# Kernel tuning notes

Hardware: AMD Instinct MI355X
Metric: run time of the kernel (lower is better)

## Reference

```python
import jax
import jax.numpy as jnp
from jax import lax

D_MODEL = 1024
BATCH = 8
SEQ = 2048
DEPTH = 2

N_META = 16
RMS_EPS = 1e-6
LN_EPS = 1e-5
D_A = D_MODEL // 2
D_B = D_MODEL // 2
CONV_A_WIDTH = 31
CONV_B_WIDTH = 3
EVEN_COLS = 2 * D_A + 3 * D_B
HEAD_DIM = 64
N_Q_HEADS = 8
N_KV_HEADS = 2
GQA_GROUP = N_Q_HEADS // N_KV_HEADS
D_ATT = N_Q_HEADS * HEAD_DIM
D_KV = N_KV_HEADS * HEAD_DIM
WINDOW = 128
BLOCK = 128
ROPE_THETA = 10000.0
RWKV_HEAD = 64
D_R = D_MODEL // 2
N_R_HEADS = D_R // RWKV_HEAD
LORA_W = 64
LORA_A = 64
LORA_G = 128
RWKV_GN_EPS = 64e-5
ATT_COLS = D_ATT + 2 * D_KV
RWKV_COLS = 3 * D_R + LORA_W + LORA_A + LORA_G
ODD_COLS = ATT_COLS + RWKV_COLS
D_FF = 2816
FF_CONV_WIDTH = 3
NEG_INF = -1e30


def rms_norm(x, g):
    xf = x.astype(jnp.float32)
    y = xf * lax.rsqrt(jnp.mean(xf * xf, axis=-1, keepdims=True) + RMS_EPS)
    return (y * g.astype(jnp.float32)).astype(x.dtype)


def layer_norm(x, g, b):
    xf = x.astype(jnp.float32)
    mu = jnp.mean(xf, axis=-1, keepdims=True)
    var = jnp.mean(jnp.square(xf - mu), axis=-1, keepdims=True)
    y = (xf - mu) * lax.rsqrt(var + LN_EPS)
    return (y * g.astype(jnp.float32) + b.astype(jnp.float32)).astype(x.dtype)


def causal_dwconv(x, w):
    k_width, ch = w.shape
    return lax.conv_general_dilated(
        x, w[:, None, :].astype(x.dtype), window_strides=(1,),
        padding=[(k_width - 1, 0)], dimension_numbers=('NWC', 'WIO', 'NWC'),
        feature_group_count=ch)


def rope(x, pos):
    half = x.shape[-1] // 2
    inv = ROPE_THETA ** (-jnp.arange(half, dtype=jnp.float32) / half)
    ang = pos.astype(jnp.float32)[:, None] * inv[None, :]
    cos = jnp.cos(ang)[None, :, None, :]
    sin = jnp.sin(ang)[None, :, None, :]
    xf = x.astype(jnp.float32)
    x1, x2 = xf[..., :half], xf[..., half:]
    return jnp.concatenate([x1 * cos - x2 * sin, x2 * cos + x1 * sin], axis=-1).astype(x.dtype)


def conformer_conv_group(a_val, a_gate, conv_w, ln_g, ln_b):
    u = a_val * jax.nn.sigmoid(a_gate)
    u = causal_dwconv(u, conv_w)
    return jax.nn.silu(layer_norm(u, ln_g, ln_b))


def short_conv_group(gate_b, gate_c, x_in, conv_w):
    return gate_b * causal_dwconv(gate_c * x_in, conv_w)


def even_mixer(h, w_in, conv_a, ln_a_g, ln_a_b, conv_b, w_out):
    p = h @ w_in
    a_val, a_gate, g_b, g_c, x_in = jnp.split(
        p, [D_A, 2 * D_A, 2 * D_A + D_B, 2 * D_A + 2 * D_B], axis=-1)
    y = jnp.concatenate([conformer_conv_group(a_val, a_gate, conv_a, ln_a_g, ln_a_b),
                         short_conv_group(g_b, g_c, x_in, conv_b)], axis=-1)
    return y @ w_out


def swa_sink_attention(q, k, v, sinks):
    bsz, t_len = q.shape[:2]
    pad = BLOCK - N_META
    t_pad = t_len + pad
    nb = t_pad // BLOCK
    padt = lambda z: jnp.pad(z, ((0, 0), (pad, 0), (0, 0), (0, 0)))
    qb = padt(q).reshape(bsz, nb, BLOCK, N_KV_HEADS, GQA_GROUP, HEAD_DIM)
    kb = padt(k).reshape(bsz, nb, BLOCK, N_KV_HEADS, HEAD_DIM)
    vb = padt(v).reshape(bsz, nb, BLOCK, N_KV_HEADS, HEAD_DIM)

    def band(z):
        prev = jnp.pad(z, ((0, 0), (1, 0), (0, 0), (0, 0), (0, 0)))[:, :-1]
        return jnp.concatenate([prev, z], axis=2)

    k_band, v_band = band(kb), band(vb)
    k_meta, v_meta = k[:, :N_META], v[:, :N_META]
    scale = HEAD_DIM ** -0.5
    s_band = jnp.einsum('bnqkgd,bnskd->bnkgqs', qb, k_band).astype(jnp.float32) * scale
    s_meta = jnp.einsum('bnqkgd,bmkd->bnkgqm', qb, k_meta).astype(jnp.float32) * scale

    blk0 = jnp.arange(nb)[:, None] * BLOCK
    t_pos = blk0 + jnp.arange(BLOCK)[None, :]
    s_pos = blk0 - BLOCK + jnp.arange(2 * BLOCK)[None, :]
    dist = t_pos[:, :, None] - s_pos[:, None, :]
    band_ok = (s_pos[:, None, :] >= BLOCK) & (dist >= 0) & (dist < WINDOW)
    meta_ok = (pad + jnp.arange(N_META))[None, None, :] <= t_pos[:, :, None]
    s_band = jnp.where(band_ok[None, :, None, None], s_band, NEG_INF)
    s_meta = jnp.where(meta_ok[None, :, None, None], s_meta, NEG_INF)
    s_sink = jnp.broadcast_to(
        sinks.astype(jnp.float32).reshape(1, 1, N_KV_HEADS, GQA_GROUP, 1, 1),
        s_band.shape[:-1] + (1,))
    prob = jax.nn.softmax(jnp.concatenate([s_band, s_meta, s_sink], axis=-1), axis=-1)
    p_band = prob[..., :2 * BLOCK].astype(v.dtype)
    p_meta = prob[..., 2 * BLOCK:2 * BLOCK + N_META].astype(v.dtype)
    out = (jnp.einsum('bnkgqs,bnskd->bnqkgd', p_band, v_band)
           + jnp.einsum('bnkgqm,bmkd->bnqkgd', p_meta, v_meta))
    return out.reshape(bsz, t_pad, D_ATT)[:, pad:]


def wkv7_scan(r, w, k, v, a, b):
    bsz, _, nh, n = r.shape

    def step(s, inp):
        r_t, w_t, k_t, v_t, a_t, b_t = inp
        sa = jnp.einsum('bhij,bhj->bhi', s, a_t)
        s = s * w_t[:, :, None, :] + sa[..., None] * b_t[:, :, None, :] + v_t[..., None] * k_t[:, :, None, :]
        return s, jnp.einsum('bhij,bhj->bhi', s, r_t)

    xs = tuple(jnp.moveaxis(z, 1, 0) for z in (r, w, k, v, a, b))
    s0 = jnp.zeros((bsz, nh, n, n), jnp.float32)
    _, y = lax.scan(step, s0, xs)
    return jnp.moveaxis(y, 0, 1)


def rwkv7_group(pr, mu, w0, w2, a0, a2, g2, k_k, k_a, r_k, lnx_g, lnx_b):
    f32 = jnp.float32
    bsz, t_len, _ = pr.shape
    pr = pr.astype(f32)
    prev = jnp.pad(pr, ((0, 0), (1, 0), (0, 0)))[:, :-1]
    pr = pr + (prev - pr) * mu.astype(f32)
    r, k, v, wd, ad, gd = jnp.split(
        pr, [D_R, 2 * D_R, 3 * D_R, 3 * D_R + LORA_W, 3 * D_R + LORA_W + LORA_A], axis=-1)
    w_log = -jax.nn.softplus(-(w0.astype(f32) + jnp.tanh(wd) @ w2.astype(f32))) - 0.5
    decay = jnp.exp(-jnp.exp(w_log))
    alpha = jax.nn.sigmoid(a0.astype(f32) + ad @ a2.astype(f32))
    g = jax.nn.sigmoid(gd) @ g2.astype(f32)
    heads = lambda z: z.reshape(bsz, t_len, N_R_HEADS, RWKV_HEAD)
    kk = heads(k * k_k.astype(f32))
    kk = kk / jnp.maximum(jnp.sqrt(jnp.sum(kk * kk, axis=-1, keepdims=True)), 1e-12)
    k = k * (1.0 + (alpha - 1.0) * k_a.astype(f32))
    r_h, k_h, v_h, a_h = heads(r), heads(k), heads(v), heads(alpha)
    y = wkv7_scan(r_h, heads(decay), k_h, v_h, -kk, kk * a_h)
    mean = jnp.mean(y, axis=-1, keepdims=True)
    var = jnp.mean(jnp.square(y - mean), axis=-1, keepdims=True)
    y = ((y - mean) * lax.rsqrt(var + RWKV_GN_EPS)).reshape(bsz, t_len, D_R)
    y = y * lnx_g.astype(f32) + lnx_b.astype(f32)
    bonus = jnp.sum(r_h * k_h * r_k.astype(f32), axis=-1, keepdims=True) * v_h
    y = y + bonus.reshape(bsz, t_len, D_R)
    return y * g


def odd_mixer(h, w_in, sinks, mu, w0, w2, a0, a2, g2, k_k, k_a, r_k, lnx_g, lnx_b, w_out):
    bsz, t_len, _ = h.shape
    p = h @ w_in
    q = p[..., :D_ATT].reshape(bsz, t_len, N_Q_HEADS, HEAD_DIM)
    k = p[..., D_ATT:D_ATT + D_KV].reshape(bsz, t_len, N_KV_HEADS, HEAD_DIM)
    v = p[..., D_ATT + D_KV:ATT_COLS].reshape(bsz, t_len, N_KV_HEADS, HEAD_DIM)
    pos = jnp.arange(t_len)
    y_att = swa_sink_attention(rope(q, pos), rope(k, pos), v, sinks)
    y_rwkv = rwkv7_group(p[..., ATT_COLS:], mu, w0, w2, a0, a2, g2, k_k, k_a, r_k, lnx_g, lnx_b)
    y = jnp.concatenate([y_att.astype(h.dtype), y_rwkv.astype(h.dtype)], axis=-1)
    return y @ w_out


def conv_glu(h, w_up, conv_w, conv_b, w_down):
    u = h @ w_up
    gate, val = u[..., :D_FF], u[..., D_FF:]
    gate = causal_dwconv(gate, conv_w) + conv_b.astype(h.dtype)
    return (jax.nn.silu(gate) * val) @ w_down


def setup_inputs(seed: int = 0) -> dict:
    key = jax.random.key(seed)
    ks = iter(jax.random.split(key, 32))
    f32 = jnp.float32
    nrm = lambda shape, s: jax.random.normal(next(ks), shape, f32) * s
    uni = lambda shape, lo, hi: jax.random.uniform(next(ks), shape, f32, lo, hi)
    ne = (DEPTH + 1) // 2
    no = DEPTH // 2
    return {
        'x': nrm((BATCH, SEQ, D_MODEL), 1.0),
        'meta_tokens': nrm((N_META, D_MODEL), 1.0),
        'norm_mix': 1.0 + nrm((DEPTH, D_MODEL), 0.02),
        'norm_ffn': 1.0 + nrm((DEPTH, D_MODEL), 0.02),
        'norm_final': 1.0 + nrm((D_MODEL,), 0.02),
        'ev_w_in': nrm((ne, D_MODEL, EVEN_COLS), D_MODEL ** -0.5),
        'ev_conv_a': nrm((ne, CONV_A_WIDTH, D_A), CONV_A_WIDTH ** -0.5),
        'ev_ln_a_g': 1.0 + nrm((ne, D_A), 0.02),
        'ev_ln_a_b': nrm((ne, D_A), 0.02),
        'ev_conv_b': nrm((ne, CONV_B_WIDTH, D_B), CONV_B_WIDTH ** -0.5),
        'ev_w_out': nrm((ne, D_A + D_B, D_MODEL), (D_A + D_B) ** -0.5),
        'od_w_in': nrm((no, D_MODEL, ODD_COLS), D_MODEL ** -0.5),
        'od_sinks': nrm((no, N_Q_HEADS), 0.5),
        'od_mu': uni((no, RWKV_COLS), 0.0, 1.0),
        'od_w0': uni((no, D_R), -6.0, -1.0),
        'od_w2': nrm((no, LORA_W, D_R), 0.1),
        'od_a0': nrm((no, D_R), 0.1),
        'od_a2': nrm((no, LORA_A, D_R), 0.1),
        'od_g2': nrm((no, LORA_G, D_R), LORA_G ** -0.5),
        'od_k_k': 0.85 + nrm((no, D_R), 0.02),
        'od_k_a': 1.0 + nrm((no, D_R), 0.02),
        'od_r_k': nrm((no, N_R_HEADS, RWKV_HEAD), 0.1),
        'od_lnx_g': 1.0 + nrm((no, D_R), 0.02),
        'od_lnx_b': nrm((no, D_R), 0.02),
        'od_w_out': nrm((no, D_ATT + D_R, D_MODEL), (D_ATT + D_R) ** -0.5),
        'ff_w_up': nrm((DEPTH, D_MODEL, 2 * D_FF), D_MODEL ** -0.5),
        'ff_conv': nrm((DEPTH, FF_CONV_WIDTH, D_FF), FF_CONV_WIDTH ** -0.5),
        'ff_conv_b': nrm((DEPTH, D_FF), 0.02),
        'ff_w_down': nrm((DEPTH, D_FF, D_MODEL), D_FF ** -0.5),
    }


def reference(x, meta_tokens, norm_mix, norm_ffn, norm_final,
              ev_w_in, ev_conv_a, ev_ln_a_g, ev_ln_a_b, ev_conv_b, ev_w_out,
              od_w_in, od_sinks, od_mu, od_w0, od_w2, od_a0, od_a2, od_g2,
              od_k_k, od_k_a, od_r_k, od_lnx_g, od_lnx_b, od_w_out,
              ff_w_up, ff_conv, ff_conv_b, ff_w_down):
    bsz = x.shape[0]
    meta = jnp.broadcast_to(meta_tokens[None].astype(x.dtype), (bsz, N_META, D_MODEL))
    h = jnp.concatenate([meta, x], axis=1)
    for i in range(DEPTH):
        hn = rms_norm(h, norm_mix[i])
        j = i // 2
        if i % 2 == 0:
            h = h + even_mixer(hn, ev_w_in[j], ev_conv_a[j], ev_ln_a_g[j], ev_ln_a_b[j],
                               ev_conv_b[j], ev_w_out[j])
        else:
            h = h + odd_mixer(hn, od_w_in[j], od_sinks[j], od_mu[j], od_w0[j], od_w2[j],
                              od_a0[j], od_a2[j], od_g2[j], od_k_k[j], od_k_a[j], od_r_k[j],
                              od_lnx_g[j], od_lnx_b[j], od_w_out[j])
        h = h + conv_glu(rms_norm(h, norm_ffn[i]), ff_w_up[i], ff_conv[i], ff_conv_b[i], ff_w_down[i])
    return rms_norm(h, norm_final)[:, N_META:]
```

## Files before the change

kernel.hip:

```cpp
#include <hip/hip_runtime.h>
#include <hip/hip_cooperative_groups.h>
#include <cstdio>
#include <cstdint>
namespace cg = cooperative_groups;

#ifndef MK_N_LAUNCHES
#define MK_N_LAUNCHES 1
#endif

constexpr int NB = 8, SEQ = 2048, NMETA = 16, TT = SEQ + NMETA, DM = 1024;
constexpr int MR = NB * SEQ;
constexpr int MP = MR + 256;
constexpr int DFF = 2816, FCH = 1408;
constexpr int NIN = 2560;
constexpr int PRW = 1792;

constexpr size_t EO_PART = (size_t)1 << 20, EO_HM = (size_t)89 << 20, EO_EDGE_G = EO_HM + (size_t)MP * DFF * 2, EO_EDGE_V = EO_EDGE_G + (size_t)65 * 2 * DFF * 4, EO_HALO = EO_EDGE_V + (size_t)65 * 2 * DFF * 4;
namespace pg8 {
#define PG8_LAS __attribute__((address_space(3)))
typedef unsigned short bf16_t;
typedef short bf16x8 __attribute__((ext_vector_type(8)));
typedef float f32x4 __attribute__((ext_vector_type(4)));
typedef unsigned u32x4 __attribute__((ext_vector_type(4)));
constexpr int BM = 256, BK = 64, HALF = 128, HTB = HALF * BK * 2  , STAGE_BYTES = 8 * HTB, NXCD = 8, WGM = 8;

__host__ __device__ __forceinline__ int lds_byte(int r, int c) { const int st = (r >> 4) * 2 + (c >> 5), rr = r & 15, cc = c & 31, ob = rr * 64 + cc * 2; return st * 1024 + (ob ^ (((ob >> 9) & 1) << 5)); }
__host__ __device__ __forceinline__ void stage_rc(int b, int& R, int& C) { const int st = b / 1024, sb = b % 1024, swz = sb ^ (((sb >> 9) & 1) << 5); R = (st >> 1) * 16 + swz / 64; C = (st & 1) * 32 + (swz % 64) / 2; }
__host__ __device__ __forceinline__ int perm32(int rho) { const int n = rho >> 4, i = rho & 15; return 8 * (i >> 2) + 4 * n + (i & 3); }

struct Unit { int pm, pn; };
struct Gemm { const bf16_t* A; const bf16_t* Bt; int M, N, K, lda, ldb; };

struct StaticOrder {
    int nM, nN, nwg, G, c;
    __host__ __device__ void init(int M, int N, int G_, int c_) { nM = M / BM; nN = N / BM; nwg = nM * nN; G = G_; c = c_; }
    __host__ __device__ bool next(int i, Unit& u) const {
        const long L = (long)i * G + c; if (L >= nwg) return false;
        int wgid = (int)L; { const int q = nwg / NXCD, r = nwg % NXCD, xcd = wgid % NXCD, off = wgid / NXCD; wgid = (xcd < r ? xcd * (q + 1) : r * (q + 1) + (xcd - r) * q) + off; }
        const int nig = WGM * nN, gid = wgid / nig, fm = gid * WGM, gsz = (nM - fm) < WGM ? (nM - fm) : WGM;
        u.pm = fm + ((wgid % nig) % gsz); u.pn = (wgid % nig) / gsz; return true;
    }
    __device__ __forceinline__ void a_ready(const Unit&) const {}
    __device__ __forceinline__ void done(const Unit&) const {}
};

__device__ __forceinline__ unsigned cvt_pk_bf16(float lo, float hi) { unsigned r; asm volatile("v_cvt_pk_bf16_f32 %0, %1, %2" : "=v"(r) : "v"(lo), "v"(hi)); return r; }
__device__ __forceinline__ u32x4 pack8(const f32x4 a, const f32x4 b) { u32x4 w; w.x = cvt_pk_bf16(a[0], a[1]); w.y = cvt_pk_bf16(a[2], a[3]); w.z = cvt_pk_bf16(b[0], b[1]); w.w = cvt_pk_bf16(b[2], b[3]); return w; }
__device__ __forceinline__ float sigmoidf_(float x) { return __builtin_amdgcn_rcpf(1.0f + __expf(-x)); }
__device__ __forceinline__ f32x4 sig4(const f32x4 x) { return (f32x4){sigmoidf_(x[0]), sigmoidf_(x[1]), sigmoidf_(x[2]), sigmoidf_(x[3])}; }
__device__ __forceinline__ float row_rstd(const float* part, int row) {
    const f32x4* p = (const f32x4*)(part + (size_t)row * 16); const f32x4 a = p[0], b = p[1], c = p[2], d = p[3];
    const float s = ((a[0] + a[1]) + (a[2] + a[3])) + ((b[0] + b[1]) + (b[2] + b[3])) + ((c[0] + c[1]) + (c[2] + c[3])) + ((d[0] + d[1]) + (d[2] + d[3]));
    return rsqrtf(s * (1.0f / 1024.0f) + 1e-6f);
}
__device__ __forceinline__ int tpos_of_row(int row) { return row < MR ? (NMETA + (row & (SEQ - 1))) : (row < MR + NMETA ? row - MR : 0); }

struct EpiIn0 {
    static constexpr bool PERM = true, AFTER_DRAIN = false;
    bf16_t* U; bf16_t* WC; bf16_t* GB; const float* part;
    __device__ __forceinline__ void operator()(const f32x4 (&acc)[2][2][4][2], const Unit& u, int wr, int wc, int fr, int fq) const {
        const int row0 = u.pm * BM + wr * 64 + fr;
#pragma unroll
        for (int ai = 0; ai < 2; ++ai)
#pragma unroll
            for (int m = 0; m < 4; ++m) {
                const int row = row0 + ai * HALF + m * 16; const float rs = row_rstd(part, row);
                if (u.pn < 8) {
                    bf16_t* dst = (u.pn < 4 ? U : WC) + (size_t)row * 512 + (u.pn & 3) * 128 + wc * 32 + 8 * fq;
                    const f32x4 a0 = acc[ai][0][m][0] * rs, a1 = acc[ai][0][m][1] * rs, b0 = acc[ai][1][m][0] * rs, b1 = acc[ai][1][m][1] * rs;
                    f32x4 o0, o1;
                    if (u.pn < 4) { o0 = a0 * sig4(b0); o1 = a1 * sig4(b1); } else { o0 = a0 * b0; o1 = a1 * b1; }
                    *(u32x4*)dst = pack8(o0, o1);
                } else {
#pragma unroll
                    for (int bj = 0; bj < 2; ++bj) { bf16_t* dst = GB + (size_t)row * 512 + (u.pn - 8) * 256 + bj * HALF + wc * 32 + 8 * fq;
                        *(u32x4*)dst = pack8(acc[ai][bj][m][0] * rs, acc[ai][bj][m][1] * rs); }
                }
            }
    }
};
struct EpiRes {
    static constexpr bool PERM = true, AFTER_DRAIN = false;
    const float* base; float* out; float* hmeta; bf16_t* Abuf; float* part; int mode;
    __device__ __forceinline__ void operator()(const f32x4 (&acc)[2][2][4][2], const Unit& u, int wr, int wc, int fr, int fq) const {
        const float* bp = u.pm < 64 ? base + (size_t)u.pm * BM * DM : hmeta; float* op = u.pm < 64 ? out + (size_t)u.pm * BM * DM : hmeta;
#pragma unroll
        for (int ai = 0; ai < 2; ++ai)
#pragma unroll
            for (int m = 0; m < 4; ++m) {
                const int lr = wr * 64 + fr + ai * HALF + m * 16, row = u.pm * BM + lr; float ss = 0.f;
#pragma unroll
                for (int bj = 0; bj < 2; ++bj) { const int col = u.pn * BM + bj * HALF + wc * 32 + 8 * fq;
                    f32x4 h0 = *(const f32x4*)(bp + (size_t)lr * DM + col), h1 = *(const f32x4*)(bp + (size_t)lr * DM + col + 4);
                    h0 += acc[ai][bj][m][0]; h1 += acc[ai][bj][m][1];
                    *(f32x4*)(op + (size_t)lr * DM + col) = h0; *(f32x4*)(op + (size_t)lr * DM + col + 4) = h1;
                    if (mode) { ss += (h0[0] * h0[0] + h0[1] * h0[1]) + (h0[2] * h0[2] + h0[3] * h0[3]) + (h1[0] * h1[0] + h1[1] * h1[1]) + (h1[2] * h1[2] + h1[3] * h1[3]);
                        *(u32x4*)(Abuf + (size_t)row * DM + col) = pack8(h0, h1); } }
                if (mode) { ss += __shfl_xor(ss, 16); ss += __shfl_xor(ss, 32); if (fq == 0) part[(size_t)row * 16 + u.pn * 4 + wc] = ss; }
            }
    }
};
__device__ __forceinline__ float dpp_ror1(float x) { return __builtin_bit_cast(float, __builtin_amdgcn_update_dpp(0, __builtin_bit_cast(int, x), 0x121, 0xF, 0xF, false)); }
__device__ __forceinline__ float dpp_ror2(float x) { return __builtin_bit_cast(float, __builtin_amdgcn_update_dpp(0, __builtin_bit_cast(int, x), 0x122, 0xF, 0xF, false)); }
__device__ __forceinline__ f32x4 ror1_4(const f32x4 v) { return (f32x4){dpp_ror1(v[0]), dpp_ror1(v[1]), dpp_ror1(v[2]), dpp_ror1(v[3])}; }
__device__ __forceinline__ f32x4 ror2_4(const f32x4 v) { return (f32x4){dpp_ror2(v[0]), dpp_ror2(v[1]), dpp_ror2(v[2]), dpp_ror2(v[3])}; }
__device__ __forceinline__ f32x4 silu4(const f32x4 z) { return z * sig4(z); }
struct EpiUpConv {
    static constexpr bool PERM = true, AFTER_DRAIN = false;
    unsigned char* ws; const float* cw; const float* cb;
    __device__ __forceinline__ void operator()(const f32x4 (&acc)[2][2][4][2], const Unit& u, int wr, int wc, int fr, int fq) const {
        bf16_t* HM = (bf16_t*)(ws + EO_HM); float* EDGE_G = (float*)(ws + EO_EDGE_G); float* EDGE_V = (float*)(ws + EO_EDGE_V); float* HALO = (float*)(ws + EO_HALO); const float* part = (const float*)(ws + EO_PART);
        const int c0 = u.pn * 128 + wc * 32 + 8 * fq, row0 = u.pm * BM + wr * 64 + fr;
        PG8_LAS f32x4* X = (PG8_LAS f32x4*)131072;
        if (fr >= 14) {
#pragma unroll
            for (int ai = 0; ai < 2; ++ai) { const float rs = row_rstd(part, row0 + ai * HALF + 48); const int sidx = ((((2 * ai + wr) * 2 + (fr - 14)) * 4 + wc) * 4 + fq) * 2; X[sidx] = acc[ai][0][3][0] * rs; X[sidx + 1] = acc[ai][0][3][1] * rs;
                if (ai == 1 && u.pm < 64 && wr == 1) { float* hp = HALO + ((size_t)(u.pm * 2 + (fr - 14))) * 2816 + c0; *(f32x4*)hp = acc[1][0][3][0] * rs; *(f32x4*)(hp + 4) = acc[1][0][3][1] * rs; } }
            if (u.pm == 64 && wr == 0) { const float rs = row_rstd(part, row0); float* hp = HALO + ((size_t)(64 * 2 + (fr - 14))) * 2816 + c0; *(f32x4*)hp = acc[0][0][0][0] * rs; *(f32x4*)(hp + 4) = acc[0][0][0][1] * rs; }
        }
        asm volatile("s_waitcnt lgkmcnt(0)\n\ts_barrier" ::: "memory");
        const f32x4 w0a = *(const f32x4*)(cw + c0), w0b = *(const f32x4*)(cw + c0 + 4), w1a = *(const f32x4*)(cw + 2816 + c0), w1b = *(const f32x4*)(cw + 2816 + c0 + 4),
                    w2a = *(const f32x4*)(cw + 5632 + c0), w2b = *(const f32x4*)(cw + 5632 + c0 + 4), bba = *(const f32x4*)(cb + c0), bbb = *(const f32x4*)(cb + c0 + 4);
#pragma unroll
        for (int ai = 0; ai < 2; ++ai) {
            const int sg = 2 * ai + wr;
            f32x4 x15a = (f32x4){0.f, 0.f, 0.f, 0.f}, x15b = x15a, x14a = x15a, x14b = x15a;
            if (sg > 0 && fr < 2) { const int b15 = ((((sg - 1) * 2 + 1) * 4 + wc) * 4 + fq) * 2, b14 = ((((sg - 1) * 2 + 0) * 4 + wc) * 4 + fq) * 2; x15a = X[b15]; x15b = X[b15 + 1]; x14a = X[b14]; x14b = X[b14 + 1]; }
            f32x4 q1a = x15a, q1b = x15b, q2a = x14a, q2b = x14b;
#pragma unroll
            for (int m = 0; m < 4; ++m) {
                const int row = row0 + ai * HALF + m * 16; const float rs = row_rstd(part, row);
                const f32x4 ga = acc[ai][0][m][0] * rs, gb = acc[ai][0][m][1] * rs;
                const f32x4 r1a = ror1_4(ga), r1b = ror1_4(gb), r2a = ror2_4(ga), r2b = ror2_4(gb);
                f32x4 p1a = r1a, p1b = r1b, p2a = r2a, p2b = r2b;
                if (m > 0) { if (fr < 1) { p1a = q1a; p1b = q1b; } if (fr < 2) { p2a = q2a; p2b = q2b; } }
                else { if (fr == 0) { p1a = x15a; p1b = x15b; p2a = x14a; p2b = x14b; } else if (fr == 1) { p2a = x15a; p2b = x15b; } }
                q1a = r1a; q1b = r1b; q2a = r2a; q2b = r2b;
                const f32x4 va = acc[ai][1][m][0] * rs, vb = acc[ai][1][m][1] * rs;
                if (sg == 0 && m == 0 && fr < 2) {
                    float* eg = EDGE_G + ((size_t)(u.pm * 2 + fr)) * 2816 + c0; float* ev = EDGE_V + ((size_t)(u.pm * 2 + fr)) * 2816 + c0;
                    *(f32x4*)eg = ga; *(f32x4*)(eg + 4) = gb; *(f32x4*)ev = va; *(f32x4*)(ev + 4) = vb;
                } else {
                    const f32x4 za = w0a * p2a + w1a * p1a + w2a * ga + bba, zb = w0b * p2b + w1b * p1b + w2b * gb + bbb;
                    *(u32x4*)(HM + (size_t)row * 2816 + c0) = pack8(silu4(za) * va, silu4(zb) * vb);
                }
                asm volatile("" ::: "memory");
            }
        }
    }
};
struct EpiIn1 {
    static constexpr bool PERM = true, AFTER_DRAIN = false;
    bf16_t* Q; bf16_t* KB; bf16_t* VB; bf16_t* PR; const float* part; const float* ropec; const float* ropes;
    __device__ __forceinline__ void operator()(const f32x4 (&acc)[2][2][4][2], const Unit& u, int wr, int wc, int fr, int fq) const {
        const int row0 = u.pm * BM + wr * 64 + fr;
#pragma unroll
        for (int ai = 0; ai < 2; ++ai)
#pragma unroll
            for (int m = 0; m < 4; ++m) {
                const int row = row0 + ai * HALF + m * 16; const float rs = row_rstd(part, row);
                if (u.pn >= 3) {
#pragma unroll
                    for (int bj = 0; bj < 2; ++bj) *(u32x4*)(PR + (size_t)row * PRW + (u.pn - 3) * 256 + bj * HALF + wc * 32 + 8 * fq) = pack8(acc[ai][bj][m][0] * rs, acc[ai][bj][m][1] * rs);
                } else {
                    const f32x4 a0 = acc[ai][0][m][0] * rs, a1 = acc[ai][0][m][1] * rs, b0 = acc[ai][1][m][0] * rs, b1 = acc[ai][1][m][1] * rs;
                    if (u.pn == 2 && wc >= 2) {
                        bf16_t* dst = VB + (size_t)row * 128 + (wc - 2) * 64 + 8 * fq;
                        *(u32x4*)dst = pack8(a0, a1); *(u32x4*)(dst + 32) = pack8(b0, b1);
                    } else {
                        const int t = tpos_of_row(row);
                        const f32x4 c0 = *(const f32x4*)(ropec + t * 32 + 8 * fq), c1 = *(const f32x4*)(ropec + t * 32 + 8 * fq + 4);
                        const f32x4 s0 = *(const f32x4*)(ropes + t * 32 + 8 * fq), s1 = *(const f32x4*)(ropes + t * 32 + 8 * fq + 4);
                        const f32x4 x0 = a0 * c0 - b0 * s0, x1 = a1 * c1 - b1 * s1, y0 = b0 * c0 + a0 * s0, y1 = b1 * c1 + a1 * s1;
                        bf16_t* dst = (u.pn == 2) ? KB + (size_t)row * 128 + wc * 64 + 8 * fq : Q + (size_t)row * 512 + (u.pn * 4 + wc) * 64 + 8 * fq;
                        *(u32x4*)dst = pack8(x0, x1); *(u32x4*)(dst + 32) = pack8(y0, y1);
                    }
                }
            }
    }
};

template <class Epi, class Sched, bool ALIGN_EPI = false, bool SP2 = false, int CK = 0, int CLDA = 0, int CLDB = 0>
__device__ __forceinline__ void gemm_phase(PG8_LAS unsigned char* lds, const Gemm g, const Sched& S, const Epi& E, const int tid_in) {
    int tid_ = tid_in; asm volatile("" : "+v"(tid_));
    const int tid = tid_, wid = __builtin_amdgcn_readfirstlane(tid >> 6), lane = tid & 63, wr = wid >> 2, wc = wid & 3, fr = lane & 15, fq = lane >> 4;
    const int K = CK ? CK : g.K, nt = K / BK; const int lda_ = CLDA ? CLDA : g.lda, ldb_ = CLDB ? CLDB : g.ldb;
    unsigned voffA[2], voffB[2];
#pragma unroll
    for (int i = 0; i < 2; ++i) { int R, C; stage_rc(tid * 16 + i * 8192, R, C); const int Rb = Epi::PERM ? ((R & ~31) + perm32(R & 31)) : R;
        voffA[i] = (unsigned)(R * lda_ + C) * 2u; voffB[i] = (unsigned)(Rb * ldb_ + C) * 2u; }
    const size_t kstep = (size_t)(BK * 2);
    const size_t hstepA = (size_t)HALF * lda_ * 2, hstepB = (size_t)HALF * ldb_ * 2;
    const size_t tstepA = 2 * hstepA, tstepB = 2 * hstepB;
    const unsigned ldsw = (unsigned)wid * 1024u;
    const int aoff = lds_byte(wr * 64 + fr, fq * 8), boff = lds_byte(wc * 32 + fr, fq * 8);
#define PG8_SA(b, h) (((b) * 2 + (h)) * HTB)
#define PG8_SB(b, h) ((4 + (b) * 2 + (h)) * HTB)
#define PG8_STAGE(bufoff, gbase, voff) do { _Pragma("unroll") for (int _i = 0; _i < 2; ++_i) \
        __builtin_amdgcn_global_load_lds((const unsigned*)((const char*)(gbase) + (voff)[_i]), (PG8_LAS unsigned*)(lds + (bufoff) + ldsw + _i * 8192), 16, 0, 0); } while (0)
#define PG8_LDA(dst, b, h) do { _Pragma("unroll") for (int m = 0; m < 4; ++m) _Pragma("unroll") for (int k = 0; k < 2; ++k) dst[m][k] = *(const PG8_LAS bf16x8*)(lds + PG8_SA(b, h) + aoff + m * 2048 + k * 1024); } while (0)
#define PG8_LDB(dst, b, h) do { _Pragma("unroll") for (int n = 0; n < 2; ++n) _Pragma("unroll") for (int k = 0; k < 2; ++k) dst[n][k] = *(const PG8_LAS bf16x8*)(lds + PG8_SB(b, h) + boff + n * 2048 + k * 1024); } while (0)
#define PG8_MMA(ai, bj, At, Bt) do { __builtin_amdgcn_s_setprio(1); _Pragma("unroll") for (int m = 0; m < 4; ++m) _Pragma("unroll") for (int n = 0; n < 2; ++n) _Pragma("unroll") for (int k = 0; k < 2; ++k) \
        acc[ai][bj][m][n] = __builtin_amdgcn_mfma_f32_16x16x32_bf16(Bt[n][k], At[m][k], acc[ai][bj][m][n], 0, 0, 0); __builtin_amdgcn_s_setprio(0); } while (0)
#define PG8_WAIT_V(n) asm volatile("s_waitcnt vmcnt(" #n ")" ::: "memory")
#define PG8_WAIT_L(n) asm volatile("s_waitcnt lgkmcnt(" #n ")" ::: "memory")
#define PG8_BAR __builtin_amdgcn_s_barrier()
#define PG8_SCHED __builtin_amdgcn_sched_barrier(0)
    Unit cur, nxt; int ui = 0;
    if (!S.next(0, cur)) return;
    f32x4 acc[2][2][4][2];
#pragma unroll
    for (int a = 0; a < 2; ++a)
#pragma unroll
        for (int b = 0; b < 2; ++b)
#pragma unroll
            for (int m = 0; m < 4; ++m)
#pragma unroll
                for (int n = 0; n < 2; ++n) acc[a][b][m][n] = (f32x4){0.f, 0.f, 0.f, 0.f};
    bf16x8 At[4][2], B0[2][2], B1[2][2];
    const char* cA = (const char*)g.A + (size_t)cur.pm * tstepA; const char* cB = (const char*)g.Bt + (size_t)cur.pn * tstepB;
    S.a_ready(cur);
    if constexpr (SP2) {
        PG8_STAGE(PG8_SB(0, 0), cB, voffB); PG8_STAGE(PG8_SB(0, 1), cB + hstepB, voffB); PG8_STAGE(PG8_SA(0, 0), cA, voffA); PG8_STAGE(PG8_SA(0, 1), cA + hstepA, voffA);
        if (wr == 1) PG8_BAR;
        PG8_WAIT_V(2); PG8_BAR;
        PG8_STAGE(PG8_SB(1, 0), cB + kstep, voffB); PG8_STAGE(PG8_SA(1, 0), cA + kstep, voffA); PG8_STAGE(PG8_SB(1, 1), cB + hstepB + kstep, voffB);
        PG8_WAIT_V(6); PG8_BAR;
    } else {
        PG8_STAGE(PG8_SB(0, 0), cB, voffB); PG8_STAGE(PG8_SA(0, 0), cA, voffA); PG8_STAGE(PG8_SB(0, 1), cB + hstepB, voffB); PG8_STAGE(PG8_SA(0, 1), cA + hstepA, voffA);
        if (wr == 1) PG8_BAR;
        PG8_WAIT_V(4); PG8_BAR;
        PG8_STAGE(PG8_SB(1, 0), cB + kstep, voffB); PG8_STAGE(PG8_SA(1, 0), cA + kstep, voffA); PG8_STAGE(PG8_SB(1, 1), cB + hstepB + kstep, voffB);
        PG8_WAIT_V(6); PG8_BAR;
    }
    for (;;) {
        const bool has_next = S.next(ui + 1, nxt);
        const char* nA = has_next ? (const char*)g.A + (size_t)nxt.pm * tstepA : cA; const char* nB = has_next ? (const char*)g.Bt + (size_t)nxt.pn * tstepB : cB;
        for (int t = 0; t < nt; t += 2) {
            const bool last = (t == nt - 2);
            const char* a1 = cA + (size_t)(t + 1) * kstep;
            const char* a2 = last ? nA : cA + (size_t)(t + 2) * kstep; const char* b2 = last ? nB : cB + (size_t)(t + 2) * kstep;
            const char* a3 = a2 + kstep; const char* b3 = b2 + kstep;
            if (last && has_next) S.a_ready(nxt);
            if constexpr (SP2) {
            PG8_LDB(B0, 0, 0); PG8_LDB(B1, 0, 1); PG8_SCHED; PG8_LDA(At, 0, 0); PG8_STAGE(PG8_SA(1, 1), a1 + hstepA, voffA);
            PG8_WAIT_V(8); PG8_WAIT_L(0); PG8_BAR; PG8_MMA(0, 0, At, B0); PG8_MMA(0, 1, At, B1); PG8_BAR; PG8_SCHED;
            PG8_LDA(At, 0, 1); PG8_STAGE(PG8_SB(0, 0), b2, voffB); PG8_STAGE(PG8_SB(0, 1), b2 + hstepB, voffB); PG8_STAGE(PG8_SA(0, 0), a2, voffA);
            PG8_WAIT_V(8); PG8_WAIT_L(0); PG8_BAR; PG8_MMA(1, 0, At, B0); PG8_MMA(1, 1, At, B1); PG8_BAR; PG8_SCHED;
            PG8_LDB(B0, 1, 0); PG8_LDB(B1, 1, 1); PG8_SCHED; PG8_LDA(At, 1, 0); PG8_STAGE(PG8_SA(0, 1), a2 + hstepA, voffA);
            PG8_WAIT_V(8); PG8_WAIT_L(0); PG8_BAR; PG8_MMA(0, 0, At, B0); PG8_MMA(0, 1, At, B1); PG8_BAR; PG8_SCHED;
            PG8_LDA(At, 1, 1); PG8_STAGE(PG8_SB(1, 0), b3, voffB); PG8_STAGE(PG8_SB(1, 1), b3 + hstepB, voffB); PG8_STAGE(PG8_SA(1, 0), a3, voffA);
            PG8_WAIT_V(8); PG8_WAIT_L(0); PG8_BAR; PG8_MMA(1, 0, At, B0); PG8_MMA(1, 1, At, B1); PG8_BAR; PG8_SCHED;
            } else {
            PG8_LDB(B0, 0, 0); PG8_SCHED; PG8_LDA(At, 0, 0); PG8_STAGE(PG8_SA(1, 1), a1 + hstepA, voffA);
            PG8_WAIT_L(8); PG8_BAR; PG8_WAIT_L(0); PG8_MMA(0, 0, At, B0); PG8_BAR; PG8_SCHED;
            PG8_LDB(B1, 0, 1); PG8_STAGE(PG8_SB(0, 0), b2, voffB);
            PG8_BAR; PG8_WAIT_L(0); PG8_MMA(0, 1, At, B1); PG8_BAR;
            PG8_LDA(At, 0, 1); PG8_STAGE(PG8_SA(0, 0), a2, voffA);
            PG8_BAR; PG8_WAIT_L(0); PG8_MMA(1, 0, At, B0); PG8_BAR; PG8_SCHED;
            PG8_STAGE(PG8_SB(0, 1), b2 + hstepB, voffB);
            PG8_WAIT_V(6); PG8_BAR; PG8_MMA(1, 1, At, B1); PG8_BAR;
            PG8_LDB(B0, 1, 0); PG8_SCHED; PG8_LDA(At, 1, 0); PG8_STAGE(PG8_SA(0, 1), a2 + hstepA, voffA);
            PG8_WAIT_L(8); PG8_BAR; PG8_WAIT_L(0); PG8_MMA(0, 0, At, B0); PG8_BAR; PG8_SCHED;
            PG8_LDB(B1, 1, 1); PG8_STAGE(PG8_SB(1, 0), b3, voffB);
            PG8_BAR; PG8_WAIT_L(0); PG8_MMA(0, 1, At, B1); PG8_BAR;
            PG8_LDA(At, 1, 1); PG8_STAGE(PG8_SA(1, 0), a3, voffA);
            PG8_BAR; PG8_WAIT_L(0); PG8_MMA(1, 0, At, B0); PG8_BAR; PG8_SCHED;
            PG8_STAGE(PG8_SB(1, 1), b3 + hstepB, voffB);
            PG8_WAIT_V(6); PG8_BAR; PG8_MMA(1, 1, At, B1); PG8_BAR;
            }
        }
        if constexpr (ALIGN_EPI) { if (wr == 0) PG8_BAR; }
        if constexpr (!Epi::AFTER_DRAIN) { E(acc, cur, wr, wc, fr, fq); S.done(cur); }
        if (!has_next) break;
#pragma unroll
        for (int a = 0; a < 2; ++a)
#pragma unroll
            for (int b = 0; b < 2; ++b)
#pragma unroll
                for (int m = 0; m < 4; ++m)
#pragma unroll
                    for (int n = 0; n < 2; ++n) acc[a][b][m][n] = (f32x4){0.f, 0.f, 0.f, 0.f};
        cur = nxt; cA = nA; cB = nB; ++ui;
        if constexpr (ALIGN_EPI) { if (wr == 1) PG8_BAR; }
    }
    PG8_WAIT_V(0);
    if constexpr (!ALIGN_EPI) { if (wr == 0) PG8_BAR; }
    PG8_BAR;
    if constexpr (Epi::AFTER_DRAIN) { E.fused(acc, cur, wr, wc, fr, fq, lds, wid, lane); S.done(cur); }
#undef PG8_SA
#undef PG8_SB
#undef PG8_STAGE
#undef PG8_LDA
#undef PG8_LDB
#undef PG8_MMA
#undef PG8_WAIT_V
#undef PG8_WAIT_L
#undef PG8_BAR
#undef PG8_SCHED
}
}

constexpr int NWAVES = 8, NTHR = 512;
constexpr int LDS_BYTES = 147456;
#define GAS __attribute__((address_space(1)))
#define LAS __attribute__((address_space(3)))
typedef unsigned short bf16;
typedef unsigned v4u __attribute__((ext_vector_type(4)));
typedef unsigned v2u __attribute__((ext_vector_type(2)));
typedef float f32x4 __attribute__((ext_vector_type(4)));
typedef float f32x2 __attribute__((ext_vector_type(2)));
typedef float f32x16 __attribute__((ext_vector_type(16)));
typedef short bf16x8 __attribute__((ext_vector_type(8)));
typedef short s16x4 __attribute__((ext_vector_type(4)));

constexpr size_t MiB = 1u << 20;
constexpr size_t WS_CTL = 0;
constexpr size_t WS_PART = 1 * MiB;
constexpr size_t WS_ROPE = 3 * MiB;
constexpr size_t WS_HMETA = 4 * MiB;
constexpr size_t WS_LORA = 5 * MiB;
constexpr size_t WS_W = 6 * MiB;
constexpr size_t W_IN0 = WS_W, W_OUT0 = W_IN0 + (size_t)NIN * DM * 2, W_UP0 = W_OUT0 + (size_t)DM * DM * 2, W_DN0 = W_UP0 + (size_t)2 * DFF * DM * 2,
                 W_IN1 = W_DN0 + (size_t)DM * DFF * 2, W_OUT1 = W_IN1 + (size_t)NIN * DM * 2, W_UP1 = W_OUT1 + (size_t)DM * DM * 2, W_DN1 = W_UP1 + (size_t)2 * DFF * DM * 2,
                 W_END = W_DN1 + (size_t)DM * DFF * 2;
constexpr size_t WS_A = 56 * MiB;
constexpr size_t WS_R = 89 * MiB;
static_assert(W_END <= WS_A && WS_A + (size_t)MP * DM * 2 <= WS_R, "ws map");
constexpr size_t R_U = WS_R, R_WC = R_U + (size_t)MP * 512 * 2, R_GB = R_WC + (size_t)MP * 512 * 2, R_Y0 = R_GB + (size_t)MP * 512 * 2;
constexpr size_t R_HM = WS_R, R_EDGE_G = R_HM + (size_t)MP * DFF * 2, R_EDGE_V = R_EDGE_G + (size_t)65 * 2 * DFF * 4, R_HALO = R_EDGE_V + (size_t)65 * 2 * DFF * 4, R_FFN_END = R_HALO + (size_t)65 * 2 * DFF * 4;
constexpr size_t R_Q = WS_R, R_KB = R_Q + (size_t)MP * 512 * 2, R_VB = R_KB + (size_t)MP * 128 * 2, R_PR = R_VB + (size_t)MP * 128 * 2, R_Y1 = R_PR + (size_t)MP * PRW * 2, R_L1_END = R_Y1 + (size_t)MP * DM * 2;
constexpr size_t WS_END = 256 * MiB;
static_assert(EO_PART == WS_PART && EO_HM == R_HM && EO_EDGE_G == R_EDGE_G && EO_EDGE_V == R_EDGE_V && EO_HALO == R_HALO, "epilogue offsets");
static_assert(R_FFN_END <= WS_END && R_L1_END <= WS_END && R_Y0 + (size_t)MP * DM * 2 <= WS_END, "ws map 2");

#define LDS_WAIT() asm volatile("s_waitcnt lgkmcnt(0)" ::: "memory")
__device__ __forceinline__ unsigned f2bf(float f) { unsigned u = __builtin_bit_cast(unsigned, f); return (u + 0x7fffu + ((u >> 16) & 1u)) >> 16; }
__device__ __forceinline__ unsigned pk2(float lo, float hi) { return f2bf(lo) | (f2bf(hi) << 16); }
__device__ __forceinline__ float bf2f(unsigned short v) { return __builtin_bit_cast(float, (unsigned)v << 16); }
__device__ __forceinline__ float bflo(unsigned w) { return __builtin_bit_cast(float, w << 16); }
__device__ __forceinline__ float bfhi(unsigned w) { return __builtin_bit_cast(float, w & 0xffff0000u); }
__device__ __forceinline__ float sigm(float x) { return __builtin_amdgcn_rcpf(1.0f + __expf(-x)); }
__device__ __forceinline__ float dppf(float x, int ctrl_sel) {
    const int v = __builtin_bit_cast(int, x); int r;
    if (ctrl_sel == 0) r = __builtin_amdgcn_update_dpp(v, v, 0xB1, 0xF, 0xF, false);
    else if (ctrl_sel == 1) r = __builtin_amdgcn_update_dpp(v, v, 0x4E, 0xF, 0xF, false);
    else if (ctrl_sel == 2) r = __builtin_amdgcn_update_dpp(v, v, 0x141, 0xF, 0xF, false);
    else r = __builtin_amdgcn_update_dpp(v, v, 0x140, 0xF, 0xF, false);
    return __builtin_bit_cast(float, r);
}
__device__ __forceinline__ float sum16(float x) { x += dppf(x, 0); x += dppf(x, 1); x += dppf(x, 2); x += dppf(x, 3); return x; }

__device__ __forceinline__ void sum16x2(float& x0, float& x1) {
    asm volatile("s_nop 1\n\t"
        "v_add_f32_dpp %0, %0, %0 quad_perm:[1,0,3,2] row_mask:0xf bank_mask:0xf\n\t"
        "v_add_f32_dpp %1, %1, %1 quad_perm:[1,0,3,2] row_mask:0xf bank_mask:0xf\n\t"
        "s_nop 0\n\t"
        "v_add_f32_dpp %0, %0, %0 quad_perm:[2,3,0,1] row_mask:0xf bank_mask:0xf\n\t"
        "v_add_f32_dpp %1, %1, %1 quad_perm:[2,3,0,1] row_mask:0xf bank_mask:0xf\n\t"
        "s_nop 0\n\t"
        "v_add_f32_dpp %0, %0, %0 row_half_mirror row_mask:0xf bank_mask:0xf\n\t"
        "v_add_f32_dpp %1, %1, %1 row_half_mirror row_mask:0xf bank_mask:0xf\n\t"
        "s_nop 0\n\t"
        "v_add_f32_dpp %0, %0, %0 row_mirror row_mask:0xf bank_mask:0xf\n\t"
        "v_add_f32_dpp %1, %1, %1 row_mirror row_mask:0xf bank_mask:0xf\n\t"
        "s_nop 1"
        : "+v"(x0), "+v"(x1));
}
__device__ __forceinline__ float sum32(float x) { x = sum16(x); x += __shfl_xor(x, 16); return x; }
__device__ __forceinline__ float wave_sum(float v) {
#pragma unroll
    for (int o = 1; o < 64; o <<= 1) v += __shfl_xor(v, o);
    return v;
}
__device__ __forceinline__ int row_of(int b, int t) { return t >= NMETA ? b * SEQ + (t - NMETA) : MR + t; }


#define XB_TMO      128
#define XB_XCNT(j)  (256  + 64 * (j))
#define XB_XSUB(j)  (1280 + 64 * (j))
#define XB_XGEN(j)  (2304 + 64 * (j))
#define XB_TOP      3328
#define XB_TOPGEN   3392
#define XCD_BAR_WORDS 3456
#define XB_SPIN_CAP (1u << 18)
constexpr int LDSCTL_OFF = 147328, MISC_OFF = LDSCTL_OFF;
__device__ __forceinline__ unsigned xb_ld(unsigned* p)              { return __hip_atomic_load(p, __ATOMIC_RELAXED, __HIP_MEMORY_SCOPE_AGENT); }
__device__ __forceinline__ unsigned xb_add(unsigned* p, unsigned v) { return __hip_atomic_fetch_add(p, v, __ATOMIC_RELAXED, __HIP_MEMORY_SCOPE_AGENT); }
__device__ __forceinline__ unsigned xb_xcc_id() { return (unsigned)__builtin_amdgcn_s_getreg((3 << 11) | 20) & 0xFu; }
#define XB_SPIN(cond, bar) do { unsigned _sp = 0; while (cond) { __builtin_amdgcn_s_sleep(1); \
    if ((++_sp & 255u) == 0u) { if (xb_ld(&(bar)[XB_TMO])) break; if (_sp > XB_SPIN_CAP) { atomicAdd(&(bar)[XB_TMO], 1u); break; } } } } while (0)
__device__ __forceinline__ void xcd_barrier_complete(unsigned* bar, unsigned x, unsigned& nloc, unsigned& nx) {
    const unsigned G = gridDim.x * gridDim.y * gridDim.z;
    unsigned sum, cnt, mine, sp = 0u;
    for (;;) {
        sum = 0u; cnt = 0u; mine = 0u;
#pragma unroll
        for (unsigned j = 0; j < 16; ++j) { const unsigned c = xb_ld(&bar[XB_XCNT(j)]); sum += c; cnt += (c > 0u) ? 1u : 0u; mine = (j == x) ? c : mine; }
        if (sum == G) break;
        __builtin_amdgcn_s_sleep(1);
        if ((++sp & 255u) == 0u) { if (xb_ld(&bar[XB_TMO])) break; if (sp > XB_SPIN_CAP) { atomicAdd(&bar[XB_TMO], 1u); break; } }
    }
    nloc = mine > 0u ? mine : 1u; nx = cnt > 0u ? cnt : 1u;
}
__device__ __forceinline__ void xcd_barrier(unsigned* bar, volatile LAS unsigned* st, bool t0) {
    asm volatile("s_waitcnt vmcnt(0)" ::: "memory");
    __syncthreads();
    if (t0) {
        const unsigned x = xb_xcc_id();
        __builtin_amdgcn_s_waitcnt(0);
        unsigned nloc = st[0], nx = st[1];
        if (nloc == 0u) { xcd_barrier_complete(bar, x, nloc, nx); st[0] = nloc; st[1] = nx; }
        const unsigned old = xb_add(&bar[XB_XSUB(x)], 1u);
        const unsigned gen = old / nloc;
        if (old + 1u == (gen + 1u) * nloc) {
            __builtin_amdgcn_fence(__ATOMIC_RELEASE, "agent");
            asm volatile("s_waitcnt vmcnt(0)" ::: "memory");
            const unsigned og = xb_add(&bar[XB_TOP], 1u);
            const unsigned tg = og / nx;
            if (og + 1u == (tg + 1u) * nx) xb_add(&bar[XB_TOPGEN], 1u);
            else XB_SPIN(xb_ld(&bar[XB_TOPGEN]) == tg, bar);
            __builtin_amdgcn_fence(__ATOMIC_ACQUIRE, "agent");
            xb_add(&bar[XB_XGEN(x)], 1u);
            asm volatile("s_waitcnt vmcnt(0)" ::: "memory");
        } else {
            XB_SPIN(xb_ld(&bar[XB_XGEN(x)]) == gen, bar);
            __builtin_amdgcn_fence(__ATOMIC_ACQUIRE, "agent");
            asm volatile("s_waitcnt vmcnt(0)" ::: "memory");
        }
    }
    __syncthreads();
}

struct Args { const float* in[29]; float* out; unsigned char* ws; int ph_lo, ph_hi; };
typedef const __attribute__((address_space(4))) Args CArgs;

struct Frame {
    LAS unsigned char* lds; int tid, lane, wave, G, wg;
    float* out; unsigned char* ws;
};

__device__ __forceinline__ int colmap(int kind, int d) {
    if (kind == 0) return d;
    const int tile = d >> 8, bj = (d >> 7) & 1, cc = d & 127;
    if (kind == 1) {
        if (tile < 4) return (bj ? 512 : 0) + 128 * tile + cc;
        if (tile < 8) return (bj ? 2048 : 1536) + 128 * (tile - 4) + cc;
        return 1024 + (d - 2048);
    }
    if (kind == 2) return (bj ? DFF : 0) + 128 * tile + cc;
    const int w = cc >> 5, dd = cc & 31;
    if (tile < 2) return 64 * (4 * tile + w) + 32 * bj + dd;
    if (tile == 2) return (w < 2 ? 512 + 64 * w : 640 + 64 * (w - 2)) + 32 * bj + dd;
    return d;
}
__device__ __forceinline__ void p0_transpose_item(const float* W, int K, int N, bf16* WT, const float* gvec, int kind, LAS float* scr, int item, int nblk, int lane) {
    const int kb = item / nblk, db = item % nblk, k0 = 64 * kb, d0 = 32 * db, n0 = colmap(kind, d0);
#pragma unroll 8
    for (int i = 0; i < 32; ++i) { const int kk = 2 * i + (lane >> 5); float v = W[(size_t)(k0 + kk) * N + n0 + (lane & 31)]; if (gvec) v *= gvec[k0 + kk]; scr[kk * 33 + (lane & 31)] = v; }
    LDS_WAIT(); asm volatile("" ::: "memory");
    const int c = lane & 7;
#pragma unroll
    for (int j = 0; j < 4; ++j) { const int n = (lane >> 3) + 8 * j; const LAS float* s = scr + (8 * c) * 33 + n;
        v4u o; o.x = pk2(s[0 * 33], s[1 * 33]); o.y = pk2(s[2 * 33], s[3 * 33]); o.z = pk2(s[4 * 33], s[5 * 33]); o.w = pk2(s[6 * 33], s[7 * 33]);
        *(GAS v4u*)(WT + (size_t)(d0 + n) * K + k0 + 8 * c) = o; }
    LDS_WAIT(); asm volatile("" ::: "memory");
}
__device__ __forceinline__ void p0_job(Frame& F, LAS float* scr, int gw, int NGW, int& base, const float* W, int K, int N, size_t dst, const float* g, int kind) {
    const int nblk = N / 32, nitems = (K / 64) * nblk;
    int it = gw - (base % NGW); if (it < 0) it += NGW;
    for (; it < nitems; it += NGW) p0_transpose_item(W, K, N, (bf16*)(F.ws + dst), g, kind, scr, it, nblk, F.lane);
    base += nitems;
}
__device__ __forceinline__ void p0_prologue(Frame& F, CArgs& A) {
    LAS float* scr = (LAS float*)(F.lds + F.wave * 16384);
    const int gw = F.wg * NWAVES + F.wave, NGW = F.G * NWAVES, lane = F.lane;
    unsigned char* ws = F.ws;
    const float* norm_mix = A.in[2]; const float* norm_ffn = A.in[3];
    int base = 0;
    p0_job(F, scr, gw, NGW, base, A.in[5], DM, NIN, W_IN0, norm_mix, 1);
    p0_job(F, scr, gw, NGW, base, A.in[10], DM, DM, W_OUT0, nullptr, 0);
    p0_job(F, scr, gw, NGW, base, A.in[25], DM, 2 * DFF, W_UP0, norm_ffn, 2);
    p0_job(F, scr, gw, NGW, base, A.in[28], DFF, DM, W_DN0, nullptr, 0);
    p0_job(F, scr, gw, NGW, base, A.in[11], DM, NIN, W_IN1, norm_mix + DM, 3);
    p0_job(F, scr, gw, NGW, base, A.in[24], DM, DM, W_OUT1, nullptr, 0);
    p0_job(F, scr, gw, NGW, base, A.in[25] + (size_t)DM * 2 * DFF, DM, 2 * DFF, W_UP1, norm_ffn + DM, 2);
    p0_job(F, scr, gw, NGW, base, A.in[28] + (size_t)DFF * DM, DFF, DM, W_DN1, nullptr, 0);
    p0_job(F, scr, gw, NGW, base, A.in[15], 64, 512, WS_LORA, nullptr, 0);
    p0_job(F, scr, gw, NGW, base, A.in[17], 64, 512, WS_LORA + 512 * 64 * 2, nullptr, 0);
    p0_job(F, scr, gw, NGW, base, A.in[18], 128, 512, WS_LORA + 2 * 512 * 64 * 2, nullptr, 0);
    const float* x = A.in[0]; const float* meta = A.in[1];
    bf16* A0 = (bf16*)(ws + WS_A); float* part = (float*)(ws + WS_PART); float* hmeta = (float*)(ws + WS_HMETA);
    for (int row = gw; row < MP; row += NGW) {
        float* pp = part + (size_t)row * 16;
        if (row < MR + NMETA) {
            const float* src = row < MR ? x + (size_t)row * DM : meta + (size_t)(row - MR) * DM;
            float ss = 0.f;
#pragma unroll
            for (int j = 0; j < 4; ++j) { const f32x4 v = *(const GAS f32x4*)(src + j * 256 + lane * 4); ss += (v[0] * v[0] + v[1] * v[1]) + (v[2] * v[2] + v[3] * v[3]);
                v2u o; o.x = pk2(v[0], v[1]); o.y = pk2(v[2], v[3]); *(GAS v2u*)(A0 + (size_t)row * DM + j * 256 + lane * 4) = o;
                if (row >= MR) *(GAS f32x4*)(hmeta + (size_t)(row - MR) * DM + j * 256 + lane * 4) = v; }
            ss = wave_sum(ss);
            if (lane < 16) pp[lane] = lane == 0 ? ss : 0.f;
        } else {
            if (lane < 16) pp[lane] = 0.f;
#pragma unroll
            for (int j = 0; j < 4; ++j) { float zf; asm volatile("v_mov_b32 %0, 0" : "=v"(zf)); *(GAS f32x4*)(hmeta + (size_t)(row - MR) * DM + j * 256 + lane * 4) = (f32x4){zf, zf, zf, zf}; }
        }
    }
    float* rc = (float*)(ws + WS_ROPE); float* rsn = rc + TT * 32;
    for (int i = gw * 64 + lane; i < TT * 32; i += NGW * 64) {
        const int t = i >> 5, d = i & 31;
        const float inv = exp2f(-(float)d * (13.287712379549449f / 32.0f));
        const float ang = (float)t * inv;
        const float rev = ang * 0.15915494309189535f; const float a = (rev - floorf(rev)) * 6.283185307179586f;
        rc[i] = __cosf(a); rsn[i] = __sinf(a);
    }
}

__device__ __forceinline__ void conv0_phase(Frame& F, CArgs& A) {
    const bf16* U = (const bf16*)(F.ws + R_U); const bf16* WC = (const bf16*)(F.ws + R_WC); const bf16* GB = (const bf16*)(F.ws + R_GB); bf16* Y0 = (bf16*)(F.ws + R_Y0);
    const float* conv_a = A.in[6]; const float* ln_g = A.in[7]; const float* ln_b = A.in[8]; const float* conv_b = A.in[9];
    const int half = F.tid >> 8, ht = F.tid & 255, c0 = 2 * ht;
    LAS float* tile = (LAS float*)(F.lds + half * 40960);
    LAS float* stats = (LAS float*)(F.lds + half * 40960 + 32768);
    float wa[31][2];
#pragma unroll
    for (int j = 0; j < 31; ++j) { const f32x2 w = *(const f32x2*)(conv_a + j * 512 + c0); wa[j][0] = w.x; wa[j][1] = w.y; }
    float wb[3][2];
#pragma unroll
    for (int j = 0; j < 3; ++j) { const f32x2 w = *(const f32x2*)(conv_b + j * 512 + c0); wb[j][0] = w.x; wb[j][1] = w.y; }
    const f32x2 lg = *(const f32x2*)(ln_g + c0), lb = *(const f32x2*)(ln_b + c0);
    const int NU = NB * 128 + 1;
    const int nhu = 2 * F.G;
    for (int u0 = 0; u0 < NU; u0 += nhu) {
        const int u = u0 + F.wg * 2 + half; const bool act = u < NU;
        int b = 0, t0 = 0; if (act) { if (u == NB * 128) { b = 0; t0 = 0; } else { b = u >> 7; t0 = 16 + 16 * (u & 127); } }
        if (act) {
            unsigned uin[46];
#pragma unroll
            for (int i = 0; i < 46; ++i) { const int t = t0 - 30 + i; uin[i] = t >= 0 ? *(const unsigned*)(U + (size_t)row_of(b, t) * 512 + c0) : 0u; }
#pragma unroll
            for (int o = 0; o < 16; ++o) { float a0 = 0.f, a1 = 0.f;
#pragma unroll
                for (int j = 0; j < 31; ++j) { a0 += wa[j][0] * bflo(uin[o + j]); a1 += wa[j][1] * bfhi(uin[o + j]); }
                *(LAS f32x2*)(tile + o * 512 + c0) = (f32x2){a0, a1}; }
        }
        __syncthreads();
        if (act) {
            const int tok = ht >> 4, q = ht & 15; float s = 0.f, ss = 0.f;
#pragma unroll
            for (int i = 0; i < 8; ++i) { const f32x4 v = *(const LAS f32x4*)(tile + tok * 512 + i * 64 + q * 4); s += (v[0] + v[1]) + (v[2] + v[3]); ss += (v[0] * v[0] + v[1] * v[1]) + (v[2] * v[2] + v[3] * v[3]); }
            s = sum16(s); ss = sum16(ss);
            if (q == 0) { const float mu = s * (1.f / 512.f); float var = ss * (1.f / 512.f) - mu * mu; var = var < 0.f ? 0.f : var; stats[tok * 2] = mu; stats[tok * 2 + 1] = rsqrtf(var + 1e-5f); }
        }
        __syncthreads();
        if (act) {
            unsigned win[18];
#pragma unroll
            for (int i = 0; i < 18; ++i) { const int t = t0 - 2 + i; win[i] = t >= 0 ? *(const unsigned*)(WC + (size_t)row_of(b, t) * 512 + c0) : 0u; }
#pragma unroll
            for (int o = 0; o < 16; ++o) {
                const int row = row_of(b, t0 + o);
                const f32x2 v = *(const LAS f32x2*)(tile + o * 512 + c0); const float mu = stats[o * 2], rs = stats[o * 2 + 1];
                float y0 = (v.x - mu) * rs * lg.x + lb.x, y1 = (v.y - mu) * rs * lg.y + lb.y; y0 *= sigm(y0); y1 *= sigm(y1);
                *(unsigned*)(Y0 + (size_t)row * DM + c0) = pk2(y0, y1);
                float z0 = 0.f, z1 = 0.f;
#pragma unroll
                for (int j = 0; j < 3; ++j) { z0 += wb[j][0] * bflo(win[o + j]); z1 += wb[j][1] * bfhi(win[o + j]); }
                const unsigned gbv = *(const unsigned*)(GB + (size_t)row * 512 + c0);
                *(unsigned*)(Y0 + (size_t)row * DM + 512 + c0) = pk2(z0 * bflo(gbv), z1 * bfhi(gbv));
            }
        }
        __syncthreads();
    }
}

__device__ __forceinline__ void ffn_fix_phase(Frame& F, CArgs& A, int layer) {
    bf16* HM = (bf16*)(F.ws + R_HM); const float* EG = (const float*)(F.ws + R_EDGE_G); const float* EV = (const float*)(F.ws + R_EDGE_V); const float* HL = (const float*)(F.ws + R_HALO);
    const float* cw = A.in[26] + (size_t)layer * 3 * DFF; const float* cb = A.in[27] + (size_t)layer * DFF;
    const int NIT = 65 * 2 * (DFF / 4);
    for (int it = F.wg * NTHR + F.tid; it < NIT; it += F.G * NTHR) {
        const int c = (it % (DFF / 4)) * 4, pl = it / (DFF / 4), pm = pl >> 1, lr = pl & 1;
        const f32x4 g0 = *(const f32x4*)(EG + (size_t)(pm * 2 + lr) * DFF + c), v = *(const f32x4*)(EV + (size_t)(pm * 2 + lr) * DFF + c);
        f32x4 a254 = (f32x4){0.f, 0.f, 0.f, 0.f}, a255 = a254;
        if (pm < 64) { const int src = (pm & 7) == 0 ? 64 : pm - 1; a254 = *(const f32x4*)(HL + (size_t)(src * 2 + 0) * DFF + c); a255 = *(const f32x4*)(HL + (size_t)(src * 2 + 1) * DFF + c); }
        const f32x4 g1 = lr == 0 ? a255 : *(const f32x4*)(EG + (size_t)(pm * 2) * DFF + c), g2 = lr == 0 ? a254 : a255;
        const f32x4 z = *(const f32x4*)(cw + c) * g2 + *(const f32x4*)(cw + DFF + c) * g1 + *(const f32x4*)(cw + 2 * DFF + c) * g0 + *(const f32x4*)(cb + c);
        const f32x4 o = z * (f32x4){sigm(z[0]), sigm(z[1]), sigm(z[2]), sigm(z[3])} * v;
        v2u ov; ov.x = pk2(o[0], o[1]); ov.y = pk2(o[2], o[3]);
        *(v2u*)(HM + (size_t)(pm * 256 + lr) * DFF + c) = ov;
    }
}

__device__ __forceinline__ int crow(int r, int hi) { return (r & 3) + 8 * (r >> 2) + 4 * hi; }
constexpr int ATT_KS = 72, ATT_VS = 232, ATT_K_BYTES = 224 * ATT_KS * 2;
__device__ __forceinline__ void attn_unit(Frame& F, const float* sinks, int b, int kvh, int qb) {
    const bf16* Q = (const bf16*)(F.ws + R_Q); const bf16* KB = (const bf16*)(F.ws + R_KB); const bf16* VB = (const bf16*)(F.ws + R_VB); bf16* Y1 = (bf16*)(F.ws + R_Y1);
    LAS bf16* Ks = (LAS bf16*)F.lds; LAS bf16* Vt = (LAS bf16*)(F.lds + ATT_K_BYTES);
    const int tid = F.tid, lane = F.lane, wave = F.wave, g = wave >> 1, half = wave & 1, qh = kvh * 4 + g, qi = lane & 31, hi = lane >> 5;
    const bool meta = qb < 0; const int q0 = meta ? 0 : 64 * qb;
#pragma unroll
    for (int i = 0; i < 4; ++i) {
        const int id = tid + 512 * i, key = id >> 3, ch = id & 7;
        if (key < 224) {
            int row = -1;
            if (key < 192) { const int sp = q0 - 128 + key; if (!meta && sp >= 0) row = b * SEQ + sp; }
            else if (key < 208) row = MR + (key - 192);
            v4u kv = (v4u){0u, 0u, 0u, 0u}, vv = (v4u){0u, 0u, 0u, 0u};
            if (row >= 0) { kv = *(const v4u*)(KB + (size_t)row * 128 + kvh * 64 + ch * 8); vv = *(const v4u*)(VB + (size_t)row * 128 + kvh * 64 + ch * 8); }
            *(LAS v4u*)(Ks + key * ATT_KS + ch * 8) = kv;
#pragma unroll
            for (int e = 0; e < 4; ++e) { Vt[(ch * 8 + 2 * e) * ATT_VS + key] = (bf16)(vv[e] & 0xffffu); Vt[(ch * 8 + 2 * e + 1) * ATT_VS + key] = (bf16)(vv[e] >> 16); }
        }
    }
    __syncthreads();
    int qrow; if (meta) { const int m = 32 * half + qi; qrow = MR + (m < NMETA ? m : NMETA - 1); } else qrow = b * SEQ + q0 + 32 * half + qi;
    bf16x8 qr[4];
#pragma unroll
    for (int k4 = 0; k4 < 4; ++k4) qr[k4] = *(const bf16x8*)(Q + (size_t)qrow * 512 + qh * 64 + 16 * k4 + 8 * hi);
    f32x16 sc[6];
#pragma unroll
    for (int i = 0; i < 6; ++i) {
        const int t = i < 5 ? half + i : 6;
        f32x16 a = (f32x16){0.f,0.f,0.f,0.f,0.f,0.f,0.f,0.f,0.f,0.f,0.f,0.f,0.f,0.f,0.f,0.f};
#pragma unroll
        for (int k4 = 0; k4 < 4; ++k4) { const bf16x8 kf = *(const LAS bf16x8*)(Ks + (32 * t + qi) * ATT_KS + 16 * k4 + 8 * hi); a = __builtin_amdgcn_mfma_f32_32x32x16_bf16(kf, qr[k4], a, 0, 0, 0); }
        sc[i] = a;
    }
    const float sink = sinks[qh]; float mx = sink;
    const int mq = 32 * half + qi;
#pragma unroll
    for (int i = 0; i < 6; ++i)
#pragma unroll
        for (int r = 0; r < 16; ++r) {
            const int kr = crow(r, hi); bool ok;
            if (i < 5) { const int dist = 128 - 32 * i + qi - kr; const int sp = q0 - 128 + 32 * (half + i) + kr; ok = !meta && dist >= 0 && dist < 128 && sp >= 0; }
            else ok = kr < NMETA && (!meta || kr <= mq);
            const float v = ok ? sc[i][r] * 0.125f : -1e30f; sc[i][r] = v; mx = fmaxf(mx, v);
        }
    mx = fmaxf(mx, __shfl_xor(mx, 32));
    float ls = 0.f;
#pragma unroll
    for (int i = 0; i < 6; ++i)
#pragma unroll
        for (int r = 0; r < 16; ++r) { const float p = __expf(sc[i][r] - mx); sc[i][r] = p; ls += p; }
    ls += __shfl_xor(ls, 32); ls += __expf(sink - mx);
    const float inv = 1.0f / ls;
    f32x16 o[2];
    o[0] = (f32x16){0.f,0.f,0.f,0.f,0.f,0.f,0.f,0.f,0.f,0.f,0.f,0.f,0.f,0.f,0.f,0.f}; o[1] = o[0];
#pragma unroll
    for (int i = 0; i < 6; ++i) {
        const int t = i < 5 ? half + i : 6;
#pragma unroll
        for (int s2 = 0; s2 < 2; ++s2) {
            v4u pw; pw.x = pg8::cvt_pk_bf16(sc[i][8 * s2 + 0], sc[i][8 * s2 + 1]); pw.y = pg8::cvt_pk_bf16(sc[i][8 * s2 + 2], sc[i][8 * s2 + 3]);
            pw.z = pg8::cvt_pk_bf16(sc[i][8 * s2 + 4], sc[i][8 * s2 + 5]); pw.w = pg8::cvt_pk_bf16(sc[i][8 * s2 + 6], sc[i][8 * s2 + 7]);
            const bf16x8 pa = __builtin_bit_cast(bf16x8, pw);
#pragma unroll
            for (int dt = 0; dt < 2; ++dt) {
                const LAS bf16* vp = Vt + (dt * 32 + qi) * ATT_VS + 32 * t + 16 * s2 + 4 * hi;
                const v2u lo = *(const LAS v2u*)vp, hh = *(const LAS v2u*)(vp + 8);
                const v4u vw = (v4u){lo.x, lo.y, hh.x, hh.y};
                o[dt] = __builtin_amdgcn_mfma_f32_32x32x16_bf16(pa, __builtin_bit_cast(bf16x8, vw), o[dt], 0, 0, 0);
            }
        }
    }
#pragma unroll
    for (int r = 0; r < 16; ++r) {
        const int qq = crow(r, hi); const float iv = __shfl(inv, qq);
        int orow; bool ok = true;
        if (meta) { const int m = 32 * half + qq; ok = m < NMETA; orow = MR + m; } else orow = b * SEQ + q0 + 32 * half + qq;
        if (ok) {
            Y1[(size_t)orow * DM + qh * 64 + qi] = (bf16)f2bf(o[0][r] * iv);
            Y1[(size_t)orow * DM + qh * 64 + 32 + qi] = (bf16)f2bf(o[1][r] * iv);
        }
    }
    __syncthreads();
}

constexpr int IMG_PT = 0, IMG_BK = 4096, IMG_VT = 8192, IMG_QT = 10240, IMG_W16 = 11264, IMG_BYTES = 11520;
constexpr int NBLK = 129, NBLK_H1 = 65;
constexpr size_t WS_IMG = 203 * MiB;
constexpr size_t WS_G = WS_A, WS_RK = WS_A + 17 * MiB, WS_ZS = WS_A + 18 * MiB;
static_assert(WS_IMG >= R_L1_END && WS_IMG + (size_t)64 * NBLK_H1 * IMG_BYTES <= WS_END, "image region");
constexpr int P_PRL = 0, P_XR = 15616, P_XK = P_XR + 4096, P_XV = P_XK + 4096, P_TW = P_XV + 4096, P_XA = P_TW + 2304, P_SG = P_XA + 2304,
              P_LW = P_SG + 4352, P_LA = P_LW + 4096, P_LG = P_LA + 4096, P_FW = P_LG + 4096, P_FK = P_FW + 4096, P_FA = P_FK + 4096, P_FB = P_FA + 4096,
              P_WC = P_FB + 4096, P_E1 = P_WC + 4096, P_E2 = P_E1 + 4608, P_ATF = P_E2 + 4608, P_RTF = P_ATF + 4096, P_M = P_RTF + 4096, P_T = P_M + 4224, P_PTF = P_T + 1088,
              P_QF = P_PTF + 4096, P_IMG = P_QF + 1088, P_END = P_IMG + IMG_BYTES;
static_assert(P_END <= 131072 && (P_IMG % 16) == 0 && (P_E1 % 16) == 0 && (P_E2 % 16) == 0, "prep lds map");
constexpr int PRS = 456;
__device__ __forceinline__ float wsum64(float x) { x = sum16(x); x += __shfl_xor(x, 16); x += __shfl_xor(x, 32); return x; }

__device__ __forceinline__ void rwkv_prep_phase(Frame& F, CArgs& A, int nbase, int cnt) {
    const bf16* PR = (const bf16*)(F.ws + R_PR);
    const bf16* w2t = (const bf16*)(F.ws + WS_LORA); const bf16* a2t = w2t + 512 * 64; const bf16* g2t = a2t + 512 * 64;
    const int tid = F.tid, lane = F.lane, wave = F.wave;
    LAS unsigned char* L = F.lds;
    LAS bf16* PRL = (LAS bf16*)(L + P_PRL);
    LAS float* XR = (LAS float*)(L + P_XR); LAS float* XK = (LAS float*)(L + P_XK); LAS float* XV = (LAS float*)(L + P_XV);
    LAS bf16* TW = (LAS bf16*)(L + P_TW); LAS bf16* XA = (LAS bf16*)(L + P_XA); LAS bf16* SG = (LAS bf16*)(L + P_SG);
    LAS float* LW = (LAS float*)(L + P_LW); LAS float* LA = (LAS float*)(L + P_LA); LAS float* LG = (LAS float*)(L + P_LG);
    LAS float* FW = (LAS float*)(L + P_FW); LAS float* FK = (LAS float*)(L + P_FK); LAS float* FA = (LAS float*)(L + P_FA); LAS float* FB = (LAS float*)(L + P_FB);
    LAS float* WC = (LAS float*)(L + P_WC); LAS bf16* E1 = (LAS bf16*)(L + P_E1); LAS bf16* E2 = (LAS bf16*)(L + P_E2);
    LAS float* ATF = (LAS float*)(L + P_ATF); LAS float* RTF = (LAS float*)(L + P_RTF); LAS float* M = (LAS float*)(L + P_M); LAS float* T = (LAS float*)(L + P_T);
    LAS float* PTF = (LAS float*)(L + P_PTF); LAS float* QF = (LAS float*)(L + P_QF);
    LAS bf16* I_PT = (LAS bf16*)(L + P_IMG + IMG_PT); LAS bf16* I_BK = (LAS bf16*)(L + P_IMG + IMG_BK); LAS bf16* I_VT = (LAS bf16*)(L + P_IMG + IMG_VT);
    LAS bf16* I_QT = (LAS bf16*)(L + P_IMG + IMG_QT); LAS float* I_W16 = (LAS float*)(L + P_IMG + IMG_W16);
    const int nunits = 64 * cnt;
    if (F.wg >= nunits) return;
    int ld_pr[2], ld_pc[2]; bool ld_ok[2];
#pragma unroll
    for (int i = 0; i < 2; ++i) { const int q = tid + 512 * i; ld_ok[i] = q < 952; ld_pr[i] = ld_ok[i] ? q / 56 : 0; ld_pc[i] = ld_ok[i] ? q % 56 : 0; }
#define PP_LOAD(id_, dst) do { const int ch_ = (id_) & 63, n_ = nbase + ((id_) >> 6), b_ = ch_ >> 3, h_ = ch_ & 7; \
        _Pragma("unroll") for (int i_ = 0; i_ < 2; ++i_) { const int pr = ld_pr[i_], pc = ld_pc[i_]; \
            const int col = pc < 8 ? 64 * h_ + 8 * pc : pc < 16 ? 512 + 64 * h_ + 8 * (pc - 8) : pc < 24 ? 1024 + 64 * h_ + 8 * (pc - 16) : 1536 + 8 * (pc - 24); \
            int gr = n_ == 0 ? MR + pr - 1 : n_ == 1 ? (pr == 0 ? MR + NMETA - 1 : b_ * SEQ + pr - 1) : b_ * SEQ + 16 * (n_ - 1) - 1 + pr; \
            const bool zero_ = (n_ == 0 && pr == 0); if (zero_) gr = MR; \
            v4u v_ = *(const v4u*)(PR + (size_t)gr * PRW + col); if (zero_) v_ = (v4u){0u, 0u, 0u, 0u}; dst[i_] = v_; } } while (0)
    v4u pf[2];
    PP_LOAD(F.wg, pf);
    int cur_chain = -1;
    float c_mu[14]; bf16x8 c_bfr[4]; f32x2 c_w0 = (f32x2){0.f, 0.f}, c_a0 = c_w0, c_kk = c_w0, c_ka = c_w0, c_rk = c_w0;
#pragma unroll
    for (int i = 0; i < 14; ++i) c_mu[i] = 0.f;
#pragma unroll
    for (int i = 0; i < 4; ++i) c_bfr[i] = (bf16x8){0, 0, 0, 0, 0, 0, 0, 0};
    const int tt = tid >> 5, jp = tid & 31, j0 = 2 * jp;
#pragma unroll 1
    for (int id = F.wg; id < nunits; id += F.G) {
    const int chain = id & 63, n = nbase + (id >> 6);
    const int b = chain >> 3, h = chain & 7, ch0 = 64 * h + j0;
    if (chain != cur_chain) {
        cur_chain = chain;
        const float* mu = A.in[13];
#pragma unroll
        for (int i = 0; i < 14; ++i) { const int c = (tid & 31) + 32 * i; const int gcol = c < 64 ? 64 * h + c : c < 128 ? 512 + 64 * h + (c - 64) : c < 192 ? 1024 + 64 * h + (c - 128) : 1536 + (c - 192); c_mu[i] = mu[gcol]; }
        { const int nb = wave & 3, grp = wave >> 2, ar = lane & 15, ak = 8 * (lane >> 4);
          if (grp == 0) { c_bfr[0] = *(const bf16x8*)(w2t + (size_t)(64 * h + 16 * nb + ar) * 64 + ak); c_bfr[1] = *(const bf16x8*)(w2t + (size_t)(64 * h + 16 * nb + ar) * 64 + 32 + ak);
                          c_bfr[2] = *(const bf16x8*)(a2t + (size_t)(64 * h + 16 * nb + ar) * 64 + ak); c_bfr[3] = *(const bf16x8*)(a2t + (size_t)(64 * h + 16 * nb + ar) * 64 + 32 + ak); }
          else {
#pragma unroll
              for (int k = 0; k < 4; ++k) c_bfr[k] = *(const bf16x8*)(g2t + (size_t)(64 * h + 16 * nb + ar) * 128 + 32 * k + ak); } }
        c_w0 = *(const f32x2*)(A.in[14] + ch0); c_a0 = *(const f32x2*)(A.in[16] + ch0); c_kk = *(const f32x2*)(A.in[19] + ch0); c_ka = *(const f32x2*)(A.in[20] + ch0); c_rk = *(const f32x2*)(A.in[21] + ch0);
    }
    const int r0 = n == 0 ? MR : b * SEQ + 16 * (n - 1);
#pragma unroll
    for (int i = 0; i < 2; ++i) if (ld_ok[i]) *(LAS v4u*)(PRL + ld_pr[i] * PRS + 8 * ld_pc[i]) = pf[i];
    if (id + F.G < nunits) PP_LOAD(id + F.G, pf);
    __syncthreads();
    {
        const int t2 = tid >> 5, l32 = tid & 31;
#pragma unroll
        for (int i = 0; i < 14; ++i) {
            const int c = l32 + 32 * i;
            const float cur = bf2f(PRL[(1 + t2) * PRS + c]), prv = bf2f(PRL[t2 * PRS + c]);
            const float x = cur + (prv - cur) * c_mu[i];
            if (c < 64) XR[t2 * 64 + c] = x; else if (c < 128) XK[t2 * 64 + c - 64] = x; else if (c < 192) XV[t2 * 64 + c - 128] = x;
            else if (c < 256) { const float e = __expf(2.0f * x); TW[t2 * 72 + c - 192] = (bf16)f2bf(1.0f - 2.0f * __builtin_amdgcn_rcpf(e + 1.0f)); }
            else if (c < 320) XA[t2 * 72 + c - 256] = (bf16)f2bf(x); else SG[t2 * 136 + c - 320] = (bf16)f2bf(sigm(x));
        }
    }
    __syncthreads();
    {
        const int nb = wave & 3, grp = wave >> 2, ar = lane & 15, ak = 8 * (lane >> 4);
        pg8::f32x4 d0 = (pg8::f32x4){0.f, 0.f, 0.f, 0.f}, d1 = d0;
        if (grp == 0) {
#pragma unroll
            for (int k = 0; k < 2; ++k) { const bf16x8 af = *(const LAS bf16x8*)(TW + ar * 72 + 32 * k + ak); d0 = __builtin_amdgcn_mfma_f32_16x16x32_bf16(af, c_bfr[k], d0, 0, 0, 0); }
#pragma unroll
            for (int k = 0; k < 2; ++k) { const bf16x8 af = *(const LAS bf16x8*)(XA + ar * 72 + 32 * k + ak); d1 = __builtin_amdgcn_mfma_f32_16x16x32_bf16(af, c_bfr[2 + k], d1, 0, 0, 0); }
#pragma unroll
            for (int r = 0; r < 4; ++r) { LW[(4 * (lane >> 4) + r) * 64 + 16 * nb + ar] = d0[r]; LA[(4 * (lane >> 4) + r) * 64 + 16 * nb + ar] = d1[r]; }
        } else {
#pragma unroll
            for (int k = 0; k < 4; ++k) { const bf16x8 af = *(const LAS bf16x8*)(SG + ar * 136 + 32 * k + ak); d0 = __builtin_amdgcn_mfma_f32_16x16x32_bf16(af, c_bfr[k], d0, 0, 0, 0); }
#pragma unroll
            for (int r = 0; r < 4; ++r) LG[(4 * (lane >> 4) + r) * 64 + 16 * nb + ar] = d0[r];
        }
    }
    __syncthreads();
    {
        const f32x2 lw = *(const LAS f32x2*)(LW + tt * 64 + j0), la = *(const LAS f32x2*)(LA + tt * 64 + j0), lg = *(const LAS f32x2*)(LG + tt * 64 + j0);
        const f32x2 xr = *(const LAS f32x2*)(XR + tt * 64 + j0), xk = *(const LAS f32x2*)(XK + tt * 64 + j0), xv = *(const LAS f32x2*)(XV + tt * 64 + j0);
        const float wd0 = __expf(-0.6065306597126334f * sigm(c_w0.x + lw.x)), wd1 = __expf(-0.6065306597126334f * sigm(c_w0.y + lw.y));
        const float al0 = sigm(c_a0.x + la.x), al1 = sigm(c_a0.y + la.y);
        const float q0 = xk.x * c_kk.x, q1 = xk.y * c_kk.y;
        const float nrm = sum32(q0 * q0 + q1 * q1); const float rn = 1.0f / fmaxf(sqrtf(nrm), 1e-12f);
        const float kk0 = q0 * rn, kk1 = q1 * rn;
        const float kn0 = xk.x * (1.0f + (al0 - 1.0f) * c_ka.x), kn1 = xk.y * (1.0f + (al1 - 1.0f) * c_ka.y);
        const float rkp = sum32(xr.x * kn0 * c_rk.x + xr.y * kn1 * c_rk.y);
        *(LAS f32x2*)(FW + tt * 64 + j0) = (f32x2){wd0, wd1}; *(LAS f32x2*)(FK + tt * 64 + j0) = (f32x2){kn0, kn1};
        *(LAS f32x2*)(FA + tt * 64 + j0) = (f32x2){-kk0, -kk1}; *(LAS f32x2*)(FB + tt * 64 + j0) = (f32x2){kk0 * al0, kk1 * al1};
        I_VT[j0 * 16 + tt] = (bf16)f2bf(xv.x); I_VT[(j0 + 1) * 16 + tt] = (bf16)f2bf(xv.y);
        if (n > 0 || b == 0) {
            *(unsigned*)((bf16*)(F.ws + WS_G) + (size_t)(r0 + tt) * 512 + ch0) = pk2(lg.x, lg.y);
            if (jp == 0) ((float*)(F.ws + WS_RK))[(size_t)(r0 + tt) * 8 + h] = rkp;
        }
    }
    __syncthreads();
    if (tid < 64) { float wc = 1.0f;
#pragma unroll
        for (int s = 0; s < 16; ++s) { wc *= FW[s * 64 + tid]; WC[s * 64 + tid] = wc; } }
    __syncthreads();
    {
        const int s = tt;
#pragma unroll
        for (int e = 0; e < 2; ++e) { const int j = j0 + e;
            const float wp = s > 0 ? WC[(s - 1) * 64 + j] : 1.0f, wcv = WC[s * 64 + j], w16 = WC[15 * 64 + j], iw = 1.0f / wcv;
            const float at = wp * FA[s * 64 + j], rt = wcv * XR[s * 64 + j], bh = FB[s * 64 + j] * iw, kh = FK[s * 64 + j] * iw;
            E1[s * 72 + j] = (bf16)f2bf(bh); E1[(16 + s) * 72 + j] = (bf16)f2bf(kh); E2[s * 72 + j] = (bf16)f2bf(at); E2[(16 + s) * 72 + j] = (bf16)f2bf(rt);
            ATF[s * 64 + j] = at; RTF[s * 64 + j] = rt;
            I_BK[j * 32 + s] = (bf16)f2bf(bh * w16); I_BK[j * 32 + 16 + s] = (bf16)f2bf(kh * w16);
            if (s == 0) { const int jt = j >> 5, jj = j & 31, hi_ = (jj >> 2) & 1, r_ = (jj & 3) + 4 * (jj >> 3); I_W16[hi_ * 32 + jt * 16 + r_] = w16; }
        }
    }
    __syncthreads();
    if (wave == 0) {
        const int m = lane & 31, hh = lane >> 5;
        f32x16 d = (f32x16){0.f,0.f,0.f,0.f,0.f,0.f,0.f,0.f,0.f,0.f,0.f,0.f,0.f,0.f,0.f,0.f};
#pragma unroll
        for (int ks = 0; ks < 4; ++ks) { const bf16x8 af = *(const LAS bf16x8*)(E1 + m * 72 + 16 * ks + 8 * hh), bfv = *(const LAS bf16x8*)(E2 + m * 72 + 16 * ks + 8 * hh); d = __builtin_amdgcn_mfma_f32_32x32x16_bf16(af, bfv, d, 0, 0, 0); }
#pragma unroll
        for (int r = 0; r < 16; ++r) { const int mr = crow(r, hh), nc = m; const int u = mr & 15, s = nc & 15; const bool keep = (nc < 16) ? (u < s) : (u <= s);
            M[mr * 33 + nc] = keep ? d[r] : 0.0f; }
    }
    __syncthreads();
    if (tid < 16) { float t[16];
#pragma unroll
        for (int s = 0; s < 16; ++s) { float acc = (tid == s) ? 1.0f : 0.0f;
#pragma unroll
            for (int u = 0; u < s; ++u) acc += t[u] * M[u * 33 + s];
            t[s] = acc; }
#pragma unroll
        for (int s = 0; s < 16; ++s) T[tid * 17 + s] = t[s]; }
    __syncthreads();
    {
        const int s = tt; float p0 = 0.f, p1 = 0.f;
#pragma unroll
        for (int u = 0; u < 16; ++u) { const float tv = T[u * 17 + s]; const f32x2 av = *(const LAS f32x2*)(ATF + u * 64 + j0); p0 += tv * av.x; p1 += tv * av.y; }
        *(LAS f32x2*)(PTF + s * 64 + j0) = (f32x2){p0, p1}; *(LAS unsigned*)(I_PT + s * 64 + j0) = pk2(p0, p1);
        if (tid < 256) { const int u = tid >> 4, sq = tid & 15; float q = 0.f;
#pragma unroll
            for (int x = 0; x < 16; ++x) q += M[(16 + u) * 33 + x] * T[x * 17 + sq];
            QF[u * 17 + sq] = q; I_QT[sq * 16 + u] = (bf16)f2bf(q); }
    }
    __syncthreads();
    {
        const int s = tt; const f32x2 rv = *(const LAS f32x2*)(RTF + s * 64 + j0); float p0 = rv.x, p1 = rv.y;
#pragma unroll
        for (int u = 0; u < 16; ++u) { const float mv = M[u * 33 + 16 + s]; const f32x2 pv = *(const LAS f32x2*)(PTF + u * 64 + j0); p0 += mv * pv.x; p1 += mv * pv.y; }
        *(LAS unsigned*)(I_PT + (16 + s) * 64 + j0) = pk2(p0, p1);
        if (tid < 256) { const int u = tid >> 4, sq = tid & 15; float q = M[(16 + u) * 33 + 16 + sq];
#pragma unroll
            for (int x = 0; x < 16; ++x) q += QF[u * 17 + x] * M[x * 33 + 16 + sq];
            I_QT[(16 + sq) * 16 + u] = (bf16)f2bf(q); }
    }
    __syncthreads();
    {
        const int nl = n - nbase;
        unsigned char* dst = F.ws + WS_IMG + ((size_t)chain * NBLK_H1 + nl) * IMG_BYTES;
        for (int q = tid; q < IMG_BYTES / 16; q += NTHR) *(v4u*)(dst + q * 16) = *(const LAS v4u*)(L + P_IMG + q * 16);
    }
    asm volatile("s_waitcnt lgkmcnt(0)\n\ts_barrier" ::: "memory");
    }
#undef PP_LOAD
}

constexpr int SL_PT = 0, SL_BK = 4352, SL_VT = SL_BK + 5120, SL_QT = SL_VT + 3072, SL_W16 = SL_QT + 1536, SL_BUF = SL_W16 + 256;
constexpr int SL_YL = 2 * SL_BUF, SL_END = SL_YL + 2 * 4096;
static_assert((SL_BUF % 16) == 0 && SL_END <= 131072, "scan lds map");

__device__ __forceinline__ void rwkv_scan(Frame& F, CArgs& A, int chain, int nlo, int nhi) {
    const int b = chain >> 3, h = chain & 7;
    const int tid = F.tid, lane = F.lane, wave = F.wave;
    LAS unsigned char* L = F.lds;
    const unsigned char* img0 = F.ws + WS_IMG + (size_t)chain * NBLK_H1 * IMG_BYTES;
    const int cnt = nhi - nlo;
#define S3_BAR() asm volatile("s_waitcnt lgkmcnt(0)\n\ts_barrier" ::: "memory")
    if (wave >= 2) {
        bf16* Y1 = (bf16*)(F.ws + R_Y1);
        const int ht = tid - 128;
        int lsrc[2], ldst[2]; bool lok[2];
#pragma unroll
        for (int i = 0; i < 2; ++i) { const int q = ht + 384 * i; lok[i] = q < IMG_BYTES / 16; lsrc[i] = lok[i] ? q * 16 : 0; int d;
            if (q < 256) d = SL_PT + (q >> 3) * 136 + (q & 7) * 16;
            else if (q < 512) d = SL_BK + ((q - 256) >> 2) * 80 + ((q - 256) & 3) * 16;
            else if (q < 640) d = SL_VT + ((q - 512) >> 1) * 48 + ((q - 512) & 1) * 16;
            else if (q < 704) d = SL_QT + ((q - 640) >> 1) * 48 + ((q - 640) & 1) * 16;
            else d = SL_W16 + (q - 704) * 16;
            ldst[i] = d; }
        const bool pw = wave < 6; const int pt = 4 * ((wave - 2) & 3) + (lane >> 4), pc = 4 * (lane & 15);
        const f32x4 c_lg = *(const f32x4*)(A.in[22] + 64 * h + pc), c_lb = *(const f32x4*)(A.in[23] + 64 * h + pc);
        const bf16* Gp = (const bf16*)(F.ws + WS_G) + 64 * h + pc; const float* RKp = (const float*)(F.ws + WS_RK) + h;
#define S3_LOAD(m, pf) do { const int mm_ = (m) < cnt ? (m) : cnt - 1; const unsigned char* ip_ = img0 + (size_t)mm_ * IMG_BYTES; pf[0] = *(const v4u*)(ip_ + lsrc[0]); pf[1] = *(const v4u*)(ip_ + lsrc[1]); } while (0)
#define S3_LAND(buf, pf) do { *(LAS v4u*)(L + (buf) * SL_BUF + ldst[0]) = pf[0]; if (lok[1]) *(LAS v4u*)(L + (buf) * SL_BUF + ldst[1]) = pf[1]; } while (0)
#define S3_PLOAD(m, gg, xv, rk) do { const int mm_ = (m) < cnt ? (m) : cnt - 1; const int nn_ = nlo + mm_; const size_t r0_ = nn_ == 0 ? (size_t)MR : (size_t)(b * SEQ + 16 * (nn_ - 1)); \
        const unsigned char* vt_ = img0 + (size_t)mm_ * IMG_BYTES + IMG_VT + pc * 32 + pt * 2; \
        gg = *(const v2u*)(Gp + (r0_ + pt) * 512); rk = RKp[(r0_ + pt) * 8]; \
        xv[0] = bf2f(*(const bf16*)(vt_)); xv[1] = bf2f(*(const bf16*)(vt_ + 32)); xv[2] = bf2f(*(const bf16*)(vt_ + 64)); xv[3] = bf2f(*(const bf16*)(vt_ + 96)); } while (0)
#define S3_HELP(m, pfN, ggC, xvC, rkC) do { \
        const int cb = (m) & 1; \
        if ((m) + 1 < cnt) S3_LAND(cb ^ 1, pfN); \
        S3_LOAD((m) + 3, pfN); \
        S3_BAR(); \
        if (pw) { const f32x4 y = *(const LAS f32x4*)(L + SL_YL + cb * 4096 + (pt * 64 + pc) * 4); \
          const int nn_ = nlo + (m); const int r0 = nn_ == 0 ? MR : b * SEQ + 16 * (nn_ - 1); \
          const float mean = sum16((y[0] + y[1]) + (y[2] + y[3])) * (1.0f / 64.0f); const f32x4 d = y - mean; \
          const float var = sum16((d[0] * d[0] + d[1] * d[1]) + (d[2] * d[2] + d[3] * d[3])) * (1.0f / 64.0f); const float rs = rsqrtf(var + 64e-5f); \
          const float g0 = bflo(ggC.x), g1 = bfhi(ggC.x), g2 = bflo(ggC.y), g3 = bfhi(ggC.y); \
          const float o0 = (d[0] * rs * c_lg[0] + c_lb[0] + rkC * xvC[0]) * g0, o1 = (d[1] * rs * c_lg[1] + c_lb[1] + rkC * xvC[1]) * g1, \
                      o2 = (d[2] * rs * c_lg[2] + c_lb[2] + rkC * xvC[2]) * g2, o3 = (d[3] * rs * c_lg[3] + c_lb[3] + rkC * xvC[3]) * g3; \
          if (nn_ > 0 || b == 0) { v2u ov; ov.x = pk2(o0, o1); ov.y = pk2(o2, o3); *(v2u*)(Y1 + (size_t)(r0 + pt) * DM + 512 + 64 * h + pc) = ov; } } \
        S3_PLOAD((m) + 2, ggC, xvC, rkC); \
    } while (0)
        v4u pfA[2], pfB[2]; v2u ggA, ggB; float xvA[4], xvB[4], rkA, rkB;
        S3_LOAD(0, pfA); S3_LAND(0, pfA); S3_LOAD(1, pfB); S3_LOAD(2, pfA);
        S3_PLOAD(0, ggA, xvA, rkA); S3_PLOAD(1, ggB, xvB, rkB);
        S3_BAR();
#pragma unroll 1
        for (int m = 0; m < cnt; m += 2) {
            S3_HELP(m, pfB, ggA, xvA, rkA);
            if (m + 1 < cnt) S3_HELP(m + 1, pfA, ggB, xvB, rkB);
        }
#undef S3_LOAD
#undef S3_LAND
#undef S3_PLOAD
#undef S3_HELP
    } else {
        const int it = wave, qi = lane & 31, hi = lane >> 5;
        f32x16 z0 = (f32x16){0.f,0.f,0.f,0.f,0.f,0.f,0.f,0.f,0.f,0.f,0.f,0.f,0.f,0.f,0.f,0.f}, z1 = z0;
        float* zs = (float*)(F.ws + WS_ZS) + ((size_t)(chain * 2 + it) * 2 * 64 + lane) * 16;
        if (nlo > 0) { z0 = *(const f32x16*)zs; z1 = *(const f32x16*)(zs + 64 * 16); }
        S3_BAR();
#define S3_PK(dst, zz, o) do { dst.x = pg8::cvt_pk_bf16(zz[o + 0], zz[o + 1]); dst.y = pg8::cvt_pk_bf16(zz[o + 2], zz[o + 3]); dst.z = pg8::cvt_pk_bf16(zz[o + 4], zz[o + 5]); dst.w = pg8::cvt_pk_bf16(zz[o + 6], zz[o + 7]); } while (0)
#pragma unroll 1
        for (int m = 0; m < cnt; ++m) {
            const int cb = m & 1;
            const LAS unsigned char* B_ = L + cb * SL_BUF;
            const bf16x8 vfr = *(const LAS bf16x8*)(B_ + SL_VT + (32 * it + qi) * 48 + hi * 16);
            const bf16x8 qf = *(const LAS bf16x8*)(B_ + SL_QT + qi * 48 + hi * 16);
            v4u aw[4];
#pragma unroll
            for (int ks = 0; ks < 4; ++ks) {
                const LAS unsigned char* pp = B_ + SL_PT + qi * 136 + (16 * ks + 4 * hi) * 2;
                const v2u lo = *(const LAS v2u*)pp, hh = *(const LAS v2u*)(pp + 16); aw[ks] = (v4u){lo.x, lo.y, hh.x, hh.y}; }
            v4u bw[2]; bf16x8 kf[2]; f32x4 wv[2][4];
            const LAS float* w16 = (const LAS float*)(B_ + SL_W16) + hi * 32;
#pragma unroll
            for (int jt = 0; jt < 2; ++jt) { const LAS unsigned char* bp = B_ + SL_BK + (32 * jt + qi) * 80;
                const v2u lo = *(const LAS v2u*)(bp + 8 * hi), hh = *(const LAS v2u*)(bp + 16 + 8 * hi); bw[jt] = (v4u){lo.x, lo.y, hh.x, hh.y};
                kf[jt] = *(const LAS bf16x8*)(bp + 32 + 16 * hi);
#pragma unroll
                for (int r4 = 0; r4 < 4; ++r4) wv[jt][r4] = *(const LAS f32x4*)(w16 + jt * 16 + 4 * r4); }
            __builtin_amdgcn_sched_barrier(0);
            v4u zb[4]; S3_PK(zb[0], z0, 0); S3_PK(zb[1], z0, 8); S3_PK(zb[2], z1, 0); S3_PK(zb[3], z1, 8);
            f32x16 acc = (f32x16){0.f,0.f,0.f,0.f,0.f,0.f,0.f,0.f,0.f,0.f,0.f,0.f,0.f,0.f,0.f,0.f};
            acc = __builtin_amdgcn_mfma_f32_32x32x16_bf16(qf, vfr, acc, 0, 0, 0);
#pragma unroll
            for (int ks = 0; ks < 4; ++ks) acc = __builtin_amdgcn_mfma_f32_32x32x16_bf16(__builtin_bit_cast(bf16x8, aw[ks]), __builtin_bit_cast(bf16x8, zb[ks]), acc, 0, 0, 0);
            f32x16 zn0, zn1;
#pragma unroll
            for (int r4 = 0; r4 < 4; ++r4)
#pragma unroll
                for (int e = 0; e < 4; ++e) { zn0[4 * r4 + e] = z0[4 * r4 + e] * wv[0][r4][e]; zn1[4 * r4 + e] = z1[4 * r4 + e] * wv[1][r4][e]; }
            { LAS float* YL = (LAS float*)(L + SL_YL + cb * 4096);
#pragma unroll
              for (int r = 8; r < 16; ++r) YL[(crow(r, hi) - 16) * 64 + 32 * it + qi] = acc[r]; }
            v4u sab; S3_PK(sab, acc, 0);
            zn0 = __builtin_amdgcn_mfma_f32_32x32x16_bf16(kf[0], vfr, zn0, 0, 0, 0);
            zn1 = __builtin_amdgcn_mfma_f32_32x32x16_bf16(kf[1], vfr, zn1, 0, 0, 0);
            zn0 = __builtin_amdgcn_mfma_f32_32x32x16_bf16(__builtin_bit_cast(bf16x8, bw[0]), __builtin_bit_cast(bf16x8, sab), zn0, 0, 0, 0);
            zn1 = __builtin_amdgcn_mfma_f32_32x32x16_bf16(__builtin_bit_cast(bf16x8, bw[1]), __builtin_bit_cast(bf16x8, sab), zn1, 0, 0, 0);
            z0 = zn0; z1 = zn1;
            S3_BAR();
        }
        if (nhi < NBLK) { *(f32x16*)zs = z0; *(f32x16*)(zs + 64 * 16) = z1; }
#undef S3_PK
    }
#undef S3_BAR
    __syncthreads();
}

__device__ __forceinline__ void final_phase(Frame& F, CArgs& A) {
    const float* part = (const float*)(F.ws + WS_PART); const float* gf = A.in[4]; float* out = F.out;
    const int gw = F.wg * NWAVES + F.wave, NGW = F.G * NWAVES, lane = F.lane;
    f32x4 gv[4];
#pragma unroll
    for (int j = 0; j < 4; ++j) gv[j] = *(const f32x4*)(gf + j * 256 + lane * 4);
    for (int row = gw; row < MR; row += NGW) {
        const float rs = pg8::row_rstd(part, row);
#pragma unroll
        for (int j = 0; j < 4; ++j) { f32x4* p = (f32x4*)(out + (size_t)row * DM + j * 256 + lane * 4); *p = (*p) * rs * gv[j]; }
    }
}


__device__ __forceinline__ void meta_res_gemm(Frame& F, const bf16* Aop, int lda, const bf16* Bop, int ldb, int K, float* hmeta, bf16* Abuf, float* part, int mode, int g) {
    const int lane = F.lane, wave = F.wave, nb = wave & 3, kh = wave >> 2, kq = 8 * (lane >> 4), r16 = lane & 15;
    const int khalf = K / 2, k0 = kh * khalf, nks = khalf / 32;
    const bf16* ap = Aop + (size_t)(MR + r16) * lda + k0 + kq;
    const bf16* bp = Bop + (size_t)(64 * g + 16 * nb + r16) * ldb + k0 + kq;
    pg8::f32x4 d = (pg8::f32x4){0.f, 0.f, 0.f, 0.f};
#pragma unroll 4
    for (int k = 0; k < nks; ++k) { const bf16x8 af = *(const bf16x8*)(ap + 32 * k); const bf16x8 bfv = *(const bf16x8*)(bp + 32 * k); d = __builtin_amdgcn_mfma_f32_16x16x32_bf16(af, bfv, d, 0, 0, 0); }
    LAS float* red = (LAS float*)F.lds;
    if (kh == 1) *(LAS pg8::f32x4*)(red + (nb * 64 + lane) * 4) = d;
    __syncthreads();
    if (kh == 0) {
        const pg8::f32x4 o = *(const LAS pg8::f32x4*)(red + (nb * 64 + lane) * 4); d += o;
        const int col = 64 * g + 16 * nb + r16;
#pragma unroll
        for (int r = 0; r < 4; ++r) { const int row = 4 * (lane >> 4) + r; float h = hmeta[(size_t)row * DM + col] + d[r]; hmeta[(size_t)row * DM + col] = h; d[r] = h;
            if (mode) Abuf[(size_t)(MR + row) * DM + col] = (bf16)f2bf(h); }
    }
    __syncthreads();
    if (mode) {
        if (kh == 0) {
#pragma unroll
            for (int r = 0; r < 4; ++r) { const float ss = sum16(d[r] * d[r]); if (r16 == 0) red[(4 * (lane >> 4) + r) * 4 + nb] = ss; }
        }
        __syncthreads();
        if (F.tid < 16) { const pg8::f32x4 v = *(const LAS pg8::f32x4*)(red + F.tid * 4); part[(size_t)(MR + F.tid) * 16 + g] = (v[0] + v[1]) + (v[2] + v[3]); }
        __syncthreads();
    }
}

#ifdef NO_ATTN
#define ATTN_UNIT(b, k, q) do { } while (0)
#else
#define ATTN_UNIT(b, k, q) attn_unit(F, A.in[12], (b), (k), (q))
#endif
constexpr int N_PHASES = 17;
#ifndef RES_SP2
#define RES_SP2 false
#endif
#ifndef DBGLAST
#define DBGLAST 6
#endif
#ifndef DBG15
#define DBG15 3
#endif
#ifndef DBG_NPH
#define DBG_NPH 18
#endif
__global__ void __launch_bounds__(NTHR, 2) hyb_fwd(Args args) {
    extern __shared__ __attribute__((aligned(16))) unsigned char lds[];
    const int lo = args.ph_lo, hi = args.ph_hi;
#if MK_N_LAUNCHES == 1
    {
        for (int u = threadIdx.x; u < (LDS_BYTES - LDSCTL_OFF) / 4; u += NTHR) ((LAS unsigned*)((LAS unsigned char*)lds + LDSCTL_OFF))[u] = 0u;
        __syncthreads();
        if (threadIdx.x == 0) (void)xb_add(&((unsigned*)(args.ws + WS_CTL))[1024 + XB_XCNT(xb_xcc_id())], 1u);
    }
#endif
    const int wave_s = __builtin_amdgcn_readfirstlane(threadIdx.x >> 6);
#ifndef PROBE_MASK
#define PROBE_MASK 0u
#endif
#pragma unroll 1
    for (int pq = 2 * lo; pq < 2 * hi; ++pq) {
        const int p = pq >> 1; if ((pq & 1) && !((PROBE_MASK >> p) & 1u)) continue;
#define PHF() CArgs* ap_ = (CArgs*)__builtin_amdgcn_kernarg_segment_ptr(); asm volatile("" : "+s"(ap_)); CArgs& A = *ap_; \
        unsigned z_; asm volatile("s_mov_b32 %0, 0" : "=s"(z_)); \
        Frame F; F.tid = (wave_s << 6) | (int)__builtin_amdgcn_mbcnt_hi(~0u, __builtin_amdgcn_mbcnt_lo(~0u, z_)); asm volatile("" : "+v"(F.tid)); \
        F.lds = (LAS unsigned char*)lds; F.lane = F.tid & 63; F.wave = __builtin_amdgcn_readfirstlane(F.tid >> 6); F.G = gridDim.x; F.wg = blockIdx.x; F.out = A.out; F.ws = A.ws; \
        unsigned char* ws = A.ws; float* part = (float*)(ws + WS_PART); float* hmeta = (float*)(ws + WS_HMETA); pg8::bf16_t* Abuf = (pg8::bf16_t*)(ws + WS_A); (void)part; (void)hmeta; (void)Abuf
        int kind, layer = 0, ch = 0, sub = 2;
        switch (p) {
            case 0: kind = 0; break; case 1: kind = 1; break; case 2: kind = 2; break; case 3: kind = 3; sub = 0; break;
            case 4: kind = 4; break; case 5: kind = 5; break; case 6: kind = 3; break;
            case 7: kind = 6; break; case 8: kind = 7; break; case 9: kind = 9; break; case 10: kind = 7; ch = 1; break; case 11: kind = 9; ch = 1; break;
            case 12: kind = 3; sub = 1; break;
            case 13: kind = 4; layer = 1; break; case 14: kind = 5; layer = 1; break; case 15: kind = 3; layer = 1; break;
            default: kind = 8; break;
        }
        if (kind == 0) { PHF(); p0_prologue(F, A); }
        else if (kind == 1) { PHF(); pg8::Gemm g{Abuf, (const pg8::bf16_t*)(ws + W_IN0), MP, NIN, DM, DM, DM}; pg8::StaticOrder S; S.init(MP, NIN, F.G, F.wg);
            pg8::EpiIn0 E{(pg8::bf16_t*)(ws + R_U), (pg8::bf16_t*)(ws + R_WC), (pg8::bf16_t*)(ws + R_GB), part};
            pg8::gemm_phase<pg8::EpiIn0, pg8::StaticOrder, true, true, DM, DM, DM>(F.lds, g, S, E, F.tid); }
        else if (kind == 2) { PHF(); conv0_phase(F, A); }
        else if (kind == 3) { PHF();
            const bool o0 = (sub == 0), o1 = (sub == 1), od = (sub == 2);
            const pg8::bf16_t* Aop = (const pg8::bf16_t*)(ws + (o0 ? R_Y0 : o1 ? R_Y1 : R_HM));
            const pg8::bf16_t* Bop = (const pg8::bf16_t*)(ws + (o0 ? W_OUT0 : o1 ? W_OUT1 : (layer ? W_DN1 : W_DN0)));
            const int Kd = od ? DFF : DM, ldbd = od ? DFF : DM;
            const float* base = o0 ? A.in[0] : (const float*)A.out;
            const pg8::Gemm g{Aop, Bop, MP, DM, Kd, Kd, ldbd};
            pg8::StaticOrder S; S.init(MR, DM, F.G, F.wg);
            pg8::EpiRes E{base, A.out, hmeta, Abuf, part, 1};
            if (od) pg8::gemm_phase<pg8::EpiRes, pg8::StaticOrder, true, RES_SP2, DFF, DFF, DFF>(F.lds, g, S, E, F.tid);
            else pg8::gemm_phase<pg8::EpiRes, pg8::StaticOrder, true, RES_SP2, DM, DM, DM>(F.lds, g, S, E, F.tid);
            if (blockIdx.x < 16) {
                CArgs* am_ = (CArgs*)__builtin_amdgcn_kernarg_segment_ptr(); asm volatile("" : "+s"(am_)); unsigned char* wsm = am_->ws;
                unsigned zm_; asm volatile("s_mov_b32 %0, 0" : "=s"(zm_));
                Frame Fm; Fm.tid = (wave_s << 6) | (int)__builtin_amdgcn_mbcnt_hi(~0u, __builtin_amdgcn_mbcnt_lo(~0u, zm_)); asm volatile("" : "+v"(Fm.tid));
                Fm.lds = (LAS unsigned char*)lds; Fm.lane = Fm.tid & 63; Fm.wave = __builtin_amdgcn_readfirstlane(Fm.tid >> 6); Fm.G = gridDim.x; Fm.wg = blockIdx.x; Fm.out = nullptr; Fm.ws = wsm;
                const bf16* Am = (const bf16*)(wsm + (o0 ? R_Y0 : o1 ? R_Y1 : R_HM));
                const bf16* Bm = (const bf16*)(wsm + (o0 ? W_OUT0 : o1 ? W_OUT1 : (layer ? W_DN1 : W_DN0)));
                meta_res_gemm(Fm, Am, od ? DFF : DM, Bm, od ? DFF : DM, od ? DFF : DM, (float*)(wsm + WS_HMETA), (bf16*)(wsm + WS_A), (float*)(wsm + WS_PART), 1, (int)blockIdx.x);
            } }
        else if (kind == 4) { PHF(); pg8::Gemm g{Abuf, (const pg8::bf16_t*)(ws + (layer ? W_UP1 : W_UP0)), MP, 2 * DFF, DM, DM, DM}; pg8::StaticOrder S; S.init(MP, 2 * DFF, F.G, F.wg);
            pg8::EpiUpConv E{ws, A.in[26] + (size_t)layer * 3 * DFF, A.in[27] + (size_t)layer * DFF};
            pg8::gemm_phase<pg8::EpiUpConv, pg8::StaticOrder, true, true, DM, DM, DM>(F.lds, g, S, E, F.tid); }
        else if (kind == 5) { PHF(); ffn_fix_phase(F, A, layer); }
        else if (kind == 6) { PHF(); pg8::Gemm g{Abuf, (const pg8::bf16_t*)(ws + W_IN1), MP, NIN, DM, DM, DM}; pg8::StaticOrder S; S.init(MP, NIN, F.G, F.wg);
            pg8::EpiIn1 E{(pg8::bf16_t*)(ws + R_Q), (pg8::bf16_t*)(ws + R_KB), (pg8::bf16_t*)(ws + R_VB), (pg8::bf16_t*)(ws + R_PR), part, (const float*)(ws + WS_ROPE), (const float*)(ws + WS_ROPE) + TT * 32};
            pg8::gemm_phase<pg8::EpiIn1, pg8::StaticOrder, true, true, DM, DM, DM>(F.lds, g, S, E, F.tid); }
        else if (kind == 7) { PHF();
            const int cnt = ch == 0 ? NBLK_H1 : NBLK - NBLK_H1, nbase = ch == 0 ? 0 : NBLK_H1;
            rwkv_prep_phase(F, A, nbase, cnt);
        }
        else if (kind == 9) { PHF();
            const int NCH = 64;
            if (F.G > NCH && F.wg < NCH) rwkv_scan(F, A, F.wg, ch == 0 ? 0 : NBLK_H1, ch == 0 ? NBLK_H1 : NBLK);
            else {
                if (F.G <= NCH) for (int c = F.wg; c < NCH; c += F.G) rwkv_scan(F, A, c, ch == 0 ? 0 : NBLK_H1, ch == 0 ? NBLK_H1 : NBLK);
                if (ch == 0) { const int NAW = F.G > NCH ? F.G - NCH : F.G, aw = F.G > NCH ? F.wg - NCH : F.wg;
                    for (int id = aw; id < 514; id += NAW) { if (id < 512) ATTN_UNIT(id >> 6, (id >> 5) & 1, id & 31); else ATTN_UNIT(0, id - 512, -1); } }
            }
        }
        else if (kind == 8) { PHF(); final_phase(F, A); }
#if MK_N_LAUNCHES == 1
        if (pq + 1 < 2 * hi) {
            if (hi > 1000) cg::this_grid().sync();
            CArgs* ab_ = (CArgs*)__builtin_amdgcn_kernarg_segment_ptr(); asm volatile("" : "+s"(ab_));
            unsigned zb_; asm volatile("s_mov_b32 %0, 0" : "=s"(zb_));
            const bool t0 = (wave_s == 0) && (__builtin_amdgcn_mbcnt_hi(~0u, __builtin_amdgcn_mbcnt_lo(~0u, zb_)) == 0u);
            xcd_barrier((unsigned*)(ab_->ws + WS_CTL) + 1024, (volatile LAS unsigned*)((LAS unsigned char*)lds + MISC_OFF) + 8, t0);
        }
#endif
    }
}

extern "C" void kernel_launch(void* const* d_in, const int* in_sizes, int n_in, void* d_out, int out_size, void* d_ws, size_t ws_size, hipStream_t stream) {
    static int grid = 0;
    if (grid == 0) {
        if (n_in != 29 || out_size != MR * DM || ws_size < WS_END) { fprintf(stderr, "kernel_launch: unexpected shapes (n_in %d out %d ws %zu)\n", n_in, out_size, ws_size); grid = -1; return; }
        int dev = 0, cus = 0, per_cu = 0;
        if (hipGetDevice(&dev) != hipSuccess || hipDeviceGetAttribute(&cus, hipDeviceAttributeMultiprocessorCount, dev) != hipSuccess) { grid = -1; return; }
        if (hipFuncSetAttribute((const void*)hyb_fwd, hipFuncAttributeMaxDynamicSharedMemorySize, LDS_BYTES) != hipSuccess) { fprintf(stderr, "kernel_launch: hipFuncSetAttribute failed\n"); grid = -1; return; }
        if (hipOccupancyMaxActiveBlocksPerMultiprocessor(&per_cu, (const void*)hyb_fwd, NTHR, LDS_BYTES) != hipSuccess || per_cu < 1) { fprintf(stderr, "kernel_launch: occupancy query says %d\n", per_cu); per_cu = 1; }
        (void)hipGetLastError();
        grid = cus;
    }
    if (grid < 0) return;
    Args a{};
    for (int i = 0; i < 29; ++i) a.in[i] = (const float*)d_in[i];
    a.out = (float*)d_out; a.ws = (unsigned char*)d_ws;
#if MK_N_LAUNCHES == 1
    if (hipMemsetAsync((char*)d_ws + WS_CTL, 0, 65536, stream) != hipSuccess) { fprintf(stderr, "kernel_launch: memset failed\n"); return; }
    a.ph_lo = 0; a.ph_hi = N_PHASES;
    void* kargs[] = {&a};
    hipError_t e = hipLaunchCooperativeKernel((const void*)hyb_fwd, dim3(grid), dim3(NTHR), kargs, LDS_BYTES, stream);
    if (e != hipSuccess) fprintf(stderr, "cooperative launch failed: %s (grid %d)\n", hipGetErrorString(e), grid);
#else
    for (int p = 0; p < N_PHASES; ++p) { a.ph_lo = p; a.ph_hi = p + 1; hipLaunchKernelGGL(hyb_fwd, dim3(grid), dim3(NTHR), LDS_BYTES, stream, a); }
#endif
}
```

Baseline: 1.614 ms.

## Block-tile residual stream layout, dual-slot RWKV prep, final stream buffer, enable RES_SP2

The residual epilogue now reads and writes the intermediate fp32 residual stream in a per-tile blocked layout, keeping natural layout only for the initial input and the final buffer. The last FFN residual writes to a separate workspace buffer, and the final norm reads from it, so the output is no longer updated in place. The RWKV prep phase processes two units per iteration in two LDS slots with an aliased, smaller LDS map and the mixing coefficients kept in LDS. This halves the number of barrier rounds. RES_SP2 is switched on by default and the meta-row GEMM is skipped on odd phases. Together these change memory access patterns and LDS pressure, and the aliased LDS offsets and the blocked-layout consistency between phases carry correctness risk.

```diff
diff --git a/kernel.hip b/kernel.hip
--- a/kernel.hip
+++ b/kernel.hip
@@ -81,9 +81,9 @@
 };
 struct EpiRes {
     static constexpr bool PERM = true, AFTER_DRAIN = false;
-    const float* base; float* out; float* hmeta; bf16_t* Abuf; float* part; int mode;
+    const float* base; float* out; float* hmeta; bf16_t* Abuf; float* part; int mode; int in_nat, out_nat;
     __device__ __forceinline__ void operator()(const f32x4 (&acc)[2][2][4][2], const Unit& u, int wr, int wc, int fr, int fq) const {
-        const float* bp = u.pm < 64 ? base + (size_t)u.pm * BM * DM : hmeta; float* op = u.pm < 64 ? out + (size_t)u.pm * BM * DM : hmeta;
+        const size_t tb = (size_t)(u.pm * 4 + u.pn) * 65536; const int wl = ((wr * 4 + wc) * 64 + fq * 16 + fr) * 8;
 #pragma unroll
         for (int ai = 0; ai < 2; ++ai)
 #pragma unroll
@@ -91,9 +91,11 @@
                 const int lr = wr * 64 + fr + ai * HALF + m * 16, row = u.pm * BM + lr; float ss = 0.f;
 #pragma unroll
                 for (int bj = 0; bj < 2; ++bj) { const int col = u.pn * BM + bj * HALF + wc * 32 + 8 * fq;
-                    f32x4 h0 = *(const f32x4*)(bp + (size_t)lr * DM + col), h1 = *(const f32x4*)(bp + (size_t)lr * DM + col + 4);
+                    const size_t nat = (size_t)row * DM + col, blk = tb + (size_t)(((ai * 4 + m) * 2 + bj) * 4096) + wl;
+                    const float* ip = base + (in_nat ? nat : blk); float* op = out + (out_nat ? nat : blk);
+                    f32x4 h0 = *(const f32x4*)ip, h1 = *(const f32x4*)(ip + 4);
                     h0 += acc[ai][bj][m][0]; h1 += acc[ai][bj][m][1];
-                    *(f32x4*)(op + (size_t)lr * DM + col) = h0; *(f32x4*)(op + (size_t)lr * DM + col + 4) = h1;
+                    *(f32x4*)op = h0; *(f32x4*)(op + 4) = h1;
                     if (mode) { ss += (h0[0] * h0[0] + h0[1] * h0[1]) + (h0[2] * h0[2] + h0[3] * h0[3]) + (h1[0] * h1[0] + h1[1] * h1[1]) + (h1[2] * h1[2] + h1[3] * h1[3]);
                         *(u32x4*)(Abuf + (size_t)row * DM + col) = pack8(h0, h1); } }
                 if (mode) { ss += __shfl_xor(ss, 16); ss += __shfl_xor(ss, 32); if (fq == 0) part[(size_t)row * 16 + u.pn * 4 + wc] = ss; }
@@ -331,7 +333,9 @@
 constexpr size_t R_HM = WS_R, R_EDGE_G = R_HM + (size_t)MP * DFF * 2, R_EDGE_V = R_EDGE_G + (size_t)65 * 2 * DFF * 4, R_HALO = R_EDGE_V + (size_t)65 * 2 * DFF * 4, R_FFN_END = R_HALO + (size_t)65 * 2 * DFF * 4;
 constexpr size_t R_Q = WS_R, R_KB = R_Q + (size_t)MP * 512 * 2, R_VB = R_KB + (size_t)MP * 128 * 2, R_PR = R_VB + (size_t)MP * 128 * 2, R_Y1 = R_PR + (size_t)MP * PRW * 2, R_L1_END = R_Y1 + (size_t)MP * DM * 2;
 constexpr size_t WS_END = 256 * MiB;
+constexpr size_t WS_HFIN = 184 * MiB;
 static_assert(EO_PART == WS_PART && EO_HM == R_HM && EO_EDGE_G == R_EDGE_G && EO_EDGE_V == R_EDGE_V && EO_HALO == R_HALO, "epilogue offsets");
+static_assert(R_FFN_END <= WS_HFIN && WS_HFIN + (size_t)MR * DM * 4 <= WS_END, "final stream buffer");
 static_assert(R_FFN_END <= WS_END && R_L1_END <= WS_END && R_Y0 + (size_t)MP * DM * 2 <= WS_END, "ws map 2");
 
 #define LDS_WAIT() asm volatile("s_waitcnt lgkmcnt(0)" ::: "memory")
@@ -684,11 +688,10 @@
 constexpr size_t WS_IMG = 203 * MiB;
 constexpr size_t WS_G = WS_A, WS_RK = WS_A + 17 * MiB, WS_ZS = WS_A + 18 * MiB;
 static_assert(WS_IMG >= R_L1_END && WS_IMG + (size_t)64 * NBLK_H1 * IMG_BYTES <= WS_END, "image region");
-constexpr int P_PRL = 0, P_XR = 15616, P_XK = P_XR + 4096, P_XV = P_XK + 4096, P_TW = P_XV + 4096, P_XA = P_TW + 2304, P_SG = P_XA + 2304,
-              P_LW = P_SG + 4352, P_LA = P_LW + 4096, P_LG = P_LA + 4096, P_FW = P_LG + 4096, P_FK = P_FW + 4096, P_FA = P_FK + 4096, P_FB = P_FA + 4096,
-              P_WC = P_FB + 4096, P_E1 = P_WC + 4096, P_E2 = P_E1 + 4608, P_ATF = P_E2 + 4608, P_RTF = P_ATF + 4096, P_M = P_RTF + 4096, P_T = P_M + 4224, P_PTF = P_T + 1088,
-              P_QF = P_PTF + 4096, P_IMG = P_QF + 1088, P_END = P_IMG + IMG_BYTES;
-static_assert(P_END <= 131072 && (P_IMG % 16) == 0 && (P_E1 % 16) == 0 && (P_E2 % 16) == 0, "prep lds map");
+constexpr int P_PRL = 0, P_FW = 0, P_FK = 4096, P_FA = 8192, P_XR = 15616, P_XK = P_XR + 4096, P_FB = P_XK, P_XV = P_XK + 4096, P_WC = P_XV,
+              P_TW = P_XV + 4096, P_XA = P_TW + 2304, P_SG = P_XA + 2304, P_E1 = P_TW, P_E2 = P_E1 + 4608, P_LW = P_TW + 9216, P_LA = P_LW + 4096, P_LG = P_LA + 4096,
+              P_ATF = P_LW, P_RTF = P_LA, P_M = P_LG + 4096, P_T = P_M + 4224, P_PTF = P_T + 1088, P_QF = P_PTF + 4096, P_IMG = P_QF + 1088, P_SLOT = P_IMG + IMG_BYTES;
+static_assert(2 * P_SLOT + 1792 <= 147328 && (P_SLOT % 16) == 0 && (P_IMG % 16) == 0 && (P_E1 % 16) == 0 && (P_E2 % 16) == 0 && P_SG + 4352 <= P_LW && P_E2 + 4608 <= P_LW, "prep lds map");
 constexpr int PRS = 456;
 __device__ __forceinline__ float wsum64(float x) { x = sum16(x); x += __shfl_xor(x, 16); x += __shfl_xor(x, 32); return x; }
 
@@ -696,46 +699,36 @@
     const bf16* PR = (const bf16*)(F.ws + R_PR);
     const bf16* w2t = (const bf16*)(F.ws + WS_LORA); const bf16* a2t = w2t + 512 * 64; const bf16* g2t = a2t + 512 * 64;
     const int tid = F.tid, lane = F.lane, wave = F.wave;
-    LAS unsigned char* L = F.lds;
-    LAS bf16* PRL = (LAS bf16*)(L + P_PRL);
-    LAS float* XR = (LAS float*)(L + P_XR); LAS float* XK = (LAS float*)(L + P_XK); LAS float* XV = (LAS float*)(L + P_XV);
-    LAS bf16* TW = (LAS bf16*)(L + P_TW); LAS bf16* XA = (LAS bf16*)(L + P_XA); LAS bf16* SG = (LAS bf16*)(L + P_SG);
-    LAS float* LW = (LAS float*)(L + P_LW); LAS float* LA = (LAS float*)(L + P_LA); LAS float* LG = (LAS float*)(L + P_LG);
-    LAS float* FW = (LAS float*)(L + P_FW); LAS float* FK = (LAS float*)(L + P_FK); LAS float* FA = (LAS float*)(L + P_FA); LAS float* FB = (LAS float*)(L + P_FB);
-    LAS float* WC = (LAS float*)(L + P_WC); LAS bf16* E1 = (LAS bf16*)(L + P_E1); LAS bf16* E2 = (LAS bf16*)(L + P_E2);
-    LAS float* ATF = (LAS float*)(L + P_ATF); LAS float* RTF = (LAS float*)(L + P_RTF); LAS float* M = (LAS float*)(L + P_M); LAS float* T = (LAS float*)(L + P_T);
-    LAS float* PTF = (LAS float*)(L + P_PTF); LAS float* QF = (LAS float*)(L + P_QF);
-    LAS bf16* I_PT = (LAS bf16*)(L + P_IMG + IMG_PT); LAS bf16* I_BK = (LAS bf16*)(L + P_IMG + IMG_BK); LAS bf16* I_VT = (LAS bf16*)(L + P_IMG + IMG_VT);
-    LAS bf16* I_QT = (LAS bf16*)(L + P_IMG + IMG_QT); LAS float* I_W16 = (LAS float*)(L + P_IMG + IMG_W16);
     const int nunits = 64 * cnt;
     if (F.wg >= nunits) return;
     int ld_pr[2], ld_pc[2]; bool ld_ok[2];
 #pragma unroll
     for (int i = 0; i < 2; ++i) { const int q = tid + 512 * i; ld_ok[i] = q < 952; ld_pr[i] = ld_ok[i] ? q / 56 : 0; ld_pc[i] = ld_ok[i] ? q % 56 : 0; }
-#define PP_LOAD(id_, dst) do { const int ch_ = (id_) & 63, n_ = nbase + ((id_) >> 6), b_ = ch_ >> 3, h_ = ch_ & 7; \
+#define PP_LOAD(id_, dst) do { const int idc_ = (id_) < nunits ? (id_) : F.wg; const int ch_ = idc_ & 63, n_ = nbase + (idc_ >> 6), b_ = ch_ >> 3, h_ = ch_ & 7; \
         _Pragma("unroll") for (int i_ = 0; i_ < 2; ++i_) { const int pr = ld_pr[i_], pc = ld_pc[i_]; \
             const int col = pc < 8 ? 64 * h_ + 8 * pc : pc < 16 ? 512 + 64 * h_ + 8 * (pc - 8) : pc < 24 ? 1024 + 64 * h_ + 8 * (pc - 16) : 1536 + 8 * (pc - 24); \
             int gr = n_ == 0 ? MR + pr - 1 : n_ == 1 ? (pr == 0 ? MR + NMETA - 1 : b_ * SEQ + pr - 1) : b_ * SEQ + 16 * (n_ - 1) - 1 + pr; \
             const bool zero_ = (n_ == 0 && pr == 0); if (zero_) gr = MR; \
             v4u v_ = *(const v4u*)(PR + (size_t)gr * PRW + col); if (zero_) v_ = (v4u){0u, 0u, 0u, 0u}; dst[i_] = v_; } } while (0)
-    v4u pf[2];
-    PP_LOAD(F.wg, pf);
+    v4u pf0[2], pf1[2];
+    PP_LOAD(F.wg, pf0); PP_LOAD(F.wg + F.G, pf1);
     int cur_chain = -1;
-    float c_mu[14]; bf16x8 c_bfr[4]; f32x2 c_w0 = (f32x2){0.f, 0.f}, c_a0 = c_w0, c_kk = c_w0, c_ka = c_w0, c_rk = c_w0;
-#pragma unroll
-    for (int i = 0; i < 14; ++i) c_mu[i] = 0.f;
+    LAS float* MU = (LAS float*)(F.lds + 2 * P_SLOT);
+    bf16x8 c_bfr[4]; f32x2 c_w0 = (f32x2){0.f, 0.f}, c_a0 = c_w0, c_kk = c_w0, c_ka = c_w0, c_rk = c_w0;
 #pragma unroll
     for (int i = 0; i < 4; ++i) c_bfr[i] = (bf16x8){0, 0, 0, 0, 0, 0, 0, 0};
+    const int tid_base = tid;
+#pragma unroll 1
+    for (int id0 = F.wg; id0 < nunits; id0 += 2 * F.G) {
+    int tid = tid_base; asm volatile("" : "+v"(tid));
+    const int lane = tid & 63, wave = __builtin_amdgcn_readfirstlane(tid >> 6);
     const int tt = tid >> 5, jp = tid & 31, j0 = 2 * jp;
-#pragma unroll 1
-    for (int id = F.wg; id < nunits; id += F.G) {
-    const int chain = id & 63, n = nbase + (id >> 6);
-    const int b = chain >> 3, h = chain & 7, ch0 = 64 * h + j0;
+    const int chain = id0 & 63, b = chain >> 3, h = chain & 7, ch0 = 64 * h + j0;
+    const bool act1 = id0 + F.G < nunits;
     if (chain != cur_chain) {
         cur_chain = chain;
         const float* mu = A.in[13];
-#pragma unroll
-        for (int i = 0; i < 14; ++i) { const int c = (tid & 31) + 32 * i; const int gcol = c < 64 ? 64 * h + c : c < 128 ? 512 + 64 * h + (c - 64) : c < 192 ? 1024 + 64 * h + (c - 128) : 1536 + (c - 192); c_mu[i] = mu[gcol]; }
+        if (tid < 448) { const int c = tid; const int gcol = c < 64 ? 64 * h + c : c < 128 ? 512 + 64 * h + (c - 64) : c < 192 ? 1024 + 64 * h + (c - 128) : 1536 + (c - 192); MU[c] = mu[gcol]; }
         { const int nb = wave & 3, grp = wave >> 2, ar = lane & 15, ak = 8 * (lane >> 4);
           if (grp == 0) { c_bfr[0] = *(const bf16x8*)(w2t + (size_t)(64 * h + 16 * nb + ar) * 64 + ak); c_bfr[1] = *(const bf16x8*)(w2t + (size_t)(64 * h + 16 * nb + ar) * 64 + 32 + ak);
                           c_bfr[2] = *(const bf16x8*)(a2t + (size_t)(64 * h + 16 * nb + ar) * 64 + ak); c_bfr[3] = *(const bf16x8*)(a2t + (size_t)(64 * h + 16 * nb + ar) * 64 + 32 + ak); }
@@ -744,43 +737,47 @@
               for (int k = 0; k < 4; ++k) c_bfr[k] = *(const bf16x8*)(g2t + (size_t)(64 * h + 16 * nb + ar) * 128 + 32 * k + ak); } }
         c_w0 = *(const f32x2*)(A.in[14] + ch0); c_a0 = *(const f32x2*)(A.in[16] + ch0); c_kk = *(const f32x2*)(A.in[19] + ch0); c_ka = *(const f32x2*)(A.in[20] + ch0); c_rk = *(const f32x2*)(A.in[21] + ch0);
     }
-    const int r0 = n == 0 ? MR : b * SEQ + 16 * (n - 1);
-#pragma unroll
-    for (int i = 0; i < 2; ++i) if (ld_ok[i]) *(LAS v4u*)(PRL + ld_pr[i] * PRS + 8 * ld_pc[i]) = pf[i];
-    if (id + F.G < nunits) PP_LOAD(id + F.G, pf);
-    __syncthreads();
-    {
+#define PP_SLOTS(...) do { _Pragma("unroll") for (int sl = 0; sl < 2; ++sl) { if (sl == 0 || act1) { \
+        LAS unsigned char* L = F.lds + sl * P_SLOT; const int n = nbase + ((id0 + sl * F.G) >> 6); const int r0 = n == 0 ? MR : b * SEQ + 16 * (n - 1); (void)L; (void)n; (void)r0; \
+        __VA_ARGS__ } } } while (0)
+#pragma unroll
+    for (int i = 0; i < 2; ++i) if (ld_ok[i]) { *(LAS v4u*)((LAS bf16*)(F.lds + P_PRL) + ld_pr[i] * PRS + 8 * ld_pc[i]) = pf0[i]; *(LAS v4u*)((LAS bf16*)(F.lds + P_SLOT + P_PRL) + ld_pr[i] * PRS + 8 * ld_pc[i]) = pf1[i]; }
+    PP_LOAD(id0 + 2 * F.G, pf0); PP_LOAD(id0 + 3 * F.G, pf1);
+    __syncthreads();
+    PP_SLOTS({
+        LAS bf16* PRL = (LAS bf16*)(L + P_PRL); LAS float* XR = (LAS float*)(L + P_XR); LAS float* XK = (LAS float*)(L + P_XK); LAS float* XV = (LAS float*)(L + P_XV);
+        LAS bf16* TW = (LAS bf16*)(L + P_TW); LAS bf16* XA = (LAS bf16*)(L + P_XA); LAS bf16* SG = (LAS bf16*)(L + P_SG);
         const int t2 = tid >> 5, l32 = tid & 31;
-#pragma unroll
-        for (int i = 0; i < 14; ++i) {
+        _Pragma("unroll") for (int i = 0; i < 14; ++i) {
             const int c = l32 + 32 * i;
             const float cur = bf2f(PRL[(1 + t2) * PRS + c]), prv = bf2f(PRL[t2 * PRS + c]);
-            const float x = cur + (prv - cur) * c_mu[i];
+            const float x = cur + (prv - cur) * MU[c];
             if (c < 64) XR[t2 * 64 + c] = x; else if (c < 128) XK[t2 * 64 + c - 64] = x; else if (c < 192) XV[t2 * 64 + c - 128] = x;
             else if (c < 256) { const float e = __expf(2.0f * x); TW[t2 * 72 + c - 192] = (bf16)f2bf(1.0f - 2.0f * __builtin_amdgcn_rcpf(e + 1.0f)); }
             else if (c < 320) XA[t2 * 72 + c - 256] = (bf16)f2bf(x); else SG[t2 * 136 + c - 320] = (bf16)f2bf(sigm(x));
         }
-    }
-    __syncthreads();
-    {
+    });
+    __syncthreads();
+    PP_SLOTS({
+        LAS bf16* TW = (LAS bf16*)(L + P_TW); LAS bf16* XA = (LAS bf16*)(L + P_XA); LAS bf16* SG = (LAS bf16*)(L + P_SG);
+        LAS float* LW = (LAS float*)(L + P_LW); LAS float* LA = (LAS float*)(L + P_LA); LAS float* LG = (LAS float*)(L + P_LG);
         const int nb = wave & 3, grp = wave >> 2, ar = lane & 15, ak = 8 * (lane >> 4);
         pg8::f32x4 d0 = (pg8::f32x4){0.f, 0.f, 0.f, 0.f}, d1 = d0;
         if (grp == 0) {
-#pragma unroll
-            for (int k = 0; k < 2; ++k) { const bf16x8 af = *(const LAS bf16x8*)(TW + ar * 72 + 32 * k + ak); d0 = __builtin_amdgcn_mfma_f32_16x16x32_bf16(af, c_bfr[k], d0, 0, 0, 0); }
-#pragma unroll
-            for (int k = 0; k < 2; ++k) { const bf16x8 af = *(const LAS bf16x8*)(XA + ar * 72 + 32 * k + ak); d1 = __builtin_amdgcn_mfma_f32_16x16x32_bf16(af, c_bfr[2 + k], d1, 0, 0, 0); }
-#pragma unroll
-            for (int r = 0; r < 4; ++r) { LW[(4 * (lane >> 4) + r) * 64 + 16 * nb + ar] = d0[r]; LA[(4 * (lane >> 4) + r) * 64 + 16 * nb + ar] = d1[r]; }
+            _Pragma("unroll") for (int k = 0; k < 2; ++k) { const bf16x8 af = *(const LAS bf16x8*)(TW + ar * 72 + 32 * k + ak); d0 = __builtin_amdgcn_mfma_f32_16x16x32_bf16(af, c_bfr[k], d0, 0, 0, 0); }
+            _Pragma("unroll") for (int k = 0; k < 2; ++k) { const bf16x8 af = *(const LAS bf16x8*)(XA + ar * 72 + 32 * k + ak); d1 = __builtin_amdgcn_mfma_f32_16x16x32_bf16(af, c_bfr[2 + k], d1, 0, 0, 0); }
+            _Pragma("unroll") for (int r = 0; r < 4; ++r) { LW[(4 * (lane >> 4) + r) * 64 + 16 * nb + ar] = d0[r]; LA[(4 * (lane >> 4) + r) * 64 + 16 * nb + ar] = d1[r]; }
         } else {
-#pragma unroll
-            for (int k = 0; k < 4; ++k) { const bf16x8 af = *(const LAS bf16x8*)(SG + ar * 136 + 32 * k + ak); d0 = __builtin_amdgcn_mfma_f32_16x16x32_bf16(af, c_bfr[k], d0, 0, 0, 0); }
-#pragma unroll
-            for (int r = 0; r < 4; ++r) LG[(4 * (lane >> 4) + r) * 64 + 16 * nb + ar] = d0[r];
-        }
-    }
-    __syncthreads();
-    {
+            _Pragma("unroll") for (int k = 0; k < 4; ++k) { const bf16x8 af = *(const LAS bf16x8*)(SG + ar * 136 + 32 * k + ak); d0 = __builtin_amdgcn_mfma_f32_16x16x32_bf16(af, c_bfr[k], d0, 0, 0, 0); }
+            _Pragma("unroll") for (int r = 0; r < 4; ++r) LG[(4 * (lane >> 4) + r) * 64 + 16 * nb + ar] = d0[r];
+        }
+    });
+    __syncthreads();
+    PP_SLOTS({
+        LAS float* XR = (LAS float*)(L + P_XR); LAS float* XK = (LAS float*)(L + P_XK); LAS float* XV = (LAS float*)(L + P_XV);
+        LAS float* LW = (LAS float*)(L + P_LW); LAS float* LA = (LAS float*)(L + P_LA); LAS float* LG = (LAS float*)(L + P_LG);
+        LAS float* FW = (LAS float*)(L + P_FW); LAS float* FK = (LAS float*)(L + P_FK); LAS float* FA = (LAS float*)(L + P_FA); LAS float* FB = (LAS float*)(L + P_FB);
+        LAS bf16* I_VT = (LAS bf16*)(L + P_IMG + IMG_VT);
         const f32x2 lw = *(const LAS f32x2*)(LW + tt * 64 + j0), la = *(const LAS f32x2*)(LA + tt * 64 + j0), lg = *(const LAS f32x2*)(LG + tt * 64 + j0);
         const f32x2 xr = *(const LAS f32x2*)(XR + tt * 64 + j0), xk = *(const LAS f32x2*)(XK + tt * 64 + j0), xv = *(const LAS f32x2*)(XV + tt * 64 + j0);
         const float wd0 = __expf(-0.6065306597126334f * sigm(c_w0.x + lw.x)), wd1 = __expf(-0.6065306597126334f * sigm(c_w0.y + lw.y));
@@ -790,6 +787,7 @@
         const float kk0 = q0 * rn, kk1 = q1 * rn;
         const float kn0 = xk.x * (1.0f + (al0 - 1.0f) * c_ka.x), kn1 = xk.y * (1.0f + (al1 - 1.0f) * c_ka.y);
         const float rkp = sum32(xr.x * kn0 * c_rk.x + xr.y * kn1 * c_rk.y);
+        asm volatile("" ::: "memory");
         *(LAS f32x2*)(FW + tt * 64 + j0) = (f32x2){wd0, wd1}; *(LAS f32x2*)(FK + tt * 64 + j0) = (f32x2){kn0, kn1};
         *(LAS f32x2*)(FA + tt * 64 + j0) = (f32x2){-kk0, -kk1}; *(LAS f32x2*)(FB + tt * 64 + j0) = (f32x2){kk0 * al0, kk1 * al1};
         I_VT[j0 * 16 + tt] = (bf16)f2bf(xv.x); I_VT[(j0 + 1) * 16 + tt] = (bf16)f2bf(xv.y);
@@ -797,16 +795,18 @@
             *(unsigned*)((bf16*)(F.ws + WS_G) + (size_t)(r0 + tt) * 512 + ch0) = pk2(lg.x, lg.y);
             if (jp == 0) ((float*)(F.ws + WS_RK))[(size_t)(r0 + tt) * 8 + h] = rkp;
         }
-    }
-    __syncthreads();
-    if (tid < 64) { float wc = 1.0f;
-#pragma unroll
-        for (int s = 0; s < 16; ++s) { wc *= FW[s * 64 + tid]; WC[s * 64 + tid] = wc; } }
-    __syncthreads();
-    {
+    });
+    __syncthreads();
+    if (tid < 128) { const int sl = tid >> 6, j = tid & 63; if (sl == 0 || act1) { LAS float* FW = (LAS float*)(F.lds + sl * P_SLOT + P_FW); LAS float* WC = (LAS float*)(F.lds + sl * P_SLOT + P_WC); float wc = 1.0f;
+#pragma unroll
+        for (int s = 0; s < 16; ++s) { wc *= FW[s * 64 + j]; WC[s * 64 + j] = wc; } } }
+    __syncthreads();
+    PP_SLOTS({
+        LAS float* XR = (LAS float*)(L + P_XR); LAS float* FK = (LAS float*)(L + P_FK); LAS float* FA = (LAS float*)(L + P_FA); LAS float* FB = (LAS float*)(L + P_FB);
+        LAS float* WC = (LAS float*)(L + P_WC); LAS bf16* E1 = (LAS bf16*)(L + P_E1); LAS bf16* E2 = (LAS bf16*)(L + P_E2); LAS float* ATF = (LAS float*)(L + P_ATF); LAS float* RTF = (LAS float*)(L + P_RTF);
+        LAS bf16* I_BK = (LAS bf16*)(L + P_IMG + IMG_BK); LAS float* I_W16 = (LAS float*)(L + P_IMG + IMG_W16);
         const int s = tt;
-#pragma unroll
-        for (int e = 0; e < 2; ++e) { const int j = j0 + e;
+        _Pragma("unroll") for (int e = 0; e < 2; ++e) { const int j = j0 + e;
             const float wp = s > 0 ? WC[(s - 1) * 64 + j] : 1.0f, wcv = WC[s * 64 + j], w16 = WC[15 * 64 + j], iw = 1.0f / wcv;
             const float at = wp * FA[s * 64 + j], rt = wcv * XR[s * 64 + j], bh = FB[s * 64 + j] * iw, kh = FK[s * 64 + j] * iw;
             E1[s * 72 + j] = (bf16)f2bf(bh); E1[(16 + s) * 72 + j] = (bf16)f2bf(kh); E2[s * 72 + j] = (bf16)f2bf(at); E2[(16 + s) * 72 + j] = (bf16)f2bf(rt);
@@ -814,9 +814,10 @@
             I_BK[j * 32 + s] = (bf16)f2bf(bh * w16); I_BK[j * 32 + 16 + s] = (bf16)f2bf(kh * w16);
             if (s == 0) { const int jt = j >> 5, jj = j & 31, hi_ = (jj >> 2) & 1, r_ = (jj & 3) + 4 * (jj >> 3); I_W16[hi_ * 32 + jt * 16 + r_] = w16; }
         }
-    }
-    __syncthreads();
-    if (wave == 0) {
+    });
+    __syncthreads();
+    if (wave < 2 && (wave == 0 || act1)) {
+        LAS unsigned char* L = F.lds + wave * P_SLOT; LAS bf16* E1 = (LAS bf16*)(L + P_E1); LAS bf16* E2 = (LAS bf16*)(L + P_E2); LAS float* M = (LAS float*)(L + P_M);
         const int m = lane & 31, hh = lane >> 5;
         f32x16 d = (f32x16){0.f,0.f,0.f,0.f,0.f,0.f,0.f,0.f,0.f,0.f,0.f,0.f,0.f,0.f,0.f,0.f};
 #pragma unroll
@@ -826,45 +827,46 @@
             M[mr * 33 + nc] = keep ? d[r] : 0.0f; }
     }
     __syncthreads();
-    if (tid < 16) { float t[16];
-#pragma unroll
-        for (int s = 0; s < 16; ++s) { float acc = (tid == s) ? 1.0f : 0.0f;
+    if ((tid & 63) < 16 && tid < 128 && (tid < 64 || act1)) { const int sl = tid >> 6, rr = tid & 15; LAS float* M = (LAS float*)(F.lds + sl * P_SLOT + P_M); LAS float* T = (LAS float*)(F.lds + sl * P_SLOT + P_T); float t[16];
+#pragma unroll
+        for (int s = 0; s < 16; ++s) { float acc = (rr == s) ? 1.0f : 0.0f;
 #pragma unroll
             for (int u = 0; u < s; ++u) acc += t[u] * M[u * 33 + s];
             t[s] = acc; }
 #pragma unroll
-        for (int s = 0; s < 16; ++s) T[tid * 17 + s] = t[s]; }
-    __syncthreads();
-    {
+        for (int s = 0; s < 16; ++s) T[rr * 17 + s] = t[s]; }
+    __syncthreads();
+    PP_SLOTS({
+        LAS float* ATF = (LAS float*)(L + P_ATF); LAS float* M = (LAS float*)(L + P_M); LAS float* T = (LAS float*)(L + P_T); LAS float* PTF = (LAS float*)(L + P_PTF); LAS float* QF = (LAS float*)(L + P_QF);
+        LAS bf16* I_PT = (LAS bf16*)(L + P_IMG + IMG_PT); LAS bf16* I_QT = (LAS bf16*)(L + P_IMG + IMG_QT);
         const int s = tt; float p0 = 0.f, p1 = 0.f;
-#pragma unroll
-        for (int u = 0; u < 16; ++u) { const float tv = T[u * 17 + s]; const f32x2 av = *(const LAS f32x2*)(ATF + u * 64 + j0); p0 += tv * av.x; p1 += tv * av.y; }
+        _Pragma("unroll") for (int u = 0; u < 16; ++u) { const float tv = T[u * 17 + s]; const f32x2 av = *(const LAS f32x2*)(ATF + u * 64 + j0); p0 += tv * av.x; p1 += tv * av.y; }
         *(LAS f32x2*)(PTF + s * 64 + j0) = (f32x2){p0, p1}; *(LAS unsigned*)(I_PT + s * 64 + j0) = pk2(p0, p1);
         if (tid < 256) { const int u = tid >> 4, sq = tid & 15; float q = 0.f;
-#pragma unroll
-            for (int x = 0; x < 16; ++x) q += M[(16 + u) * 33 + x] * T[x * 17 + sq];
+            _Pragma("unroll") for (int x = 0; x < 16; ++x) q += M[(16 + u) * 33 + x] * T[x * 17 + sq];
             QF[u * 17 + sq] = q; I_QT[sq * 16 + u] = (bf16)f2bf(q); }
-    }
-    __syncthreads();
-    {
+    });
+    __syncthreads();
+    PP_SLOTS({
+        LAS float* RTF = (LAS float*)(L + P_RTF); LAS float* M = (LAS float*)(L + P_M); LAS float* PTF = (LAS float*)(L + P_PTF); LAS float* QF = (LAS float*)(L + P_QF);
+        LAS bf16* I_PT = (LAS bf16*)(L + P_IMG + IMG_PT); LAS bf16* I_QT = (LAS bf16*)(L + P_IMG + IMG_QT);
         const int s = tt; const f32x2 rv = *(const LAS f32x2*)(RTF + s * 64 + j0); float p0 = rv.x, p1 = rv.y;
-#pragma unroll
-        for (int u = 0; u < 16; ++u) { const float mv = M[u * 33 + 16 + s]; const f32x2 pv = *(const LAS f32x2*)(PTF + u * 64 + j0); p0 += mv * pv.x; p1 += mv * pv.y; }
+        _Pragma("unroll") for (int u = 0; u < 16; ++u) { const float mv = M[u * 33 + 16 + s]; const f32x2 pv = *(const LAS f32x2*)(PTF + u * 64 + j0); p0 += mv * pv.x; p1 += mv * pv.y; }
         *(LAS unsigned*)(I_PT + (16 + s) * 64 + j0) = pk2(p0, p1);
         if (tid < 256) { const int u = tid >> 4, sq = tid & 15; float q = M[(16 + u) * 33 + 16 + sq];
-#pragma unroll
-            for (int x = 0; x < 16; ++x) q += QF[u * 17 + x] * M[x * 33 + 16 + sq];
+            _Pragma("unroll") for (int x = 0; x < 16; ++x) q += QF[u * 17 + x] * M[x * 33 + 16 + sq];
             I_QT[(16 + sq) * 16 + u] = (bf16)f2bf(q); }
-    }
-    __syncthreads();
-    {
+    });
+    __syncthreads();
+    PP_SLOTS({
         const int nl = n - nbase;
         unsigned char* dst = F.ws + WS_IMG + ((size_t)chain * NBLK_H1 + nl) * IMG_BYTES;
         for (int q = tid; q < IMG_BYTES / 16; q += NTHR) *(v4u*)(dst + q * 16) = *(const LAS v4u*)(L + P_IMG + q * 16);
-    }
+    });
     asm volatile("s_waitcnt lgkmcnt(0)\n\ts_barrier" ::: "memory");
     }
 #undef PP_LOAD
+#undef PP_SLOTS
 }
 
 constexpr int SL_PT = 0, SL_BK = 4352, SL_VT = SL_BK + 5120, SL_QT = SL_VT + 3072, SL_W16 = SL_QT + 1536, SL_BUF = SL_W16 + 256;
@@ -983,7 +985,7 @@
 }
 
 __device__ __forceinline__ void final_phase(Frame& F, CArgs& A) {
-    const float* part = (const float*)(F.ws + WS_PART); const float* gf = A.in[4]; float* out = F.out;
+    const float* part = (const float*)(F.ws + WS_PART); const float* gf = A.in[4]; float* out = F.out; const float* hin = (const float*)(F.ws + WS_HFIN);
     const int gw = F.wg * NWAVES + F.wave, NGW = F.G * NWAVES, lane = F.lane;
     f32x4 gv[4];
 #pragma unroll
@@ -991,10 +993,9 @@
     for (int row = gw; row < MR; row += NGW) {
         const float rs = pg8::row_rstd(part, row);
 #pragma unroll
-        for (int j = 0; j < 4; ++j) { f32x4* p = (f32x4*)(out + (size_t)row * DM + j * 256 + lane * 4); *p = (*p) * rs * gv[j]; }
-    }
-}
-
+        for (int j = 0; j < 4; ++j) { const size_t o = (size_t)row * DM + j * 256 + lane * 4; *(f32x4*)(out + o) = *(const f32x4*)(hin + o) * rs * gv[j]; }
+    }
+}
 
 __device__ __forceinline__ void meta_res_gemm(Frame& F, const bf16* Aop, int lda, const bf16* Bop, int ldb, int K, float* hmeta, bf16* Abuf, float* part, int mode, int g) {
     const int lane = F.lane, wave = F.wave, nb = wave & 3, kh = wave >> 2, kq = 8 * (lane >> 4), r16 = lane & 15;
@@ -1033,7 +1034,7 @@
 #endif
 constexpr int N_PHASES = 17;
 #ifndef RES_SP2
-#define RES_SP2 false
+#define RES_SP2 true
 #endif
 #ifndef DBGLAST
 #define DBGLAST 6
@@ -1088,10 +1089,11 @@
             const float* base = o0 ? A.in[0] : (const float*)A.out;
             const pg8::Gemm g{Aop, Bop, MP, DM, Kd, Kd, ldbd};
             pg8::StaticOrder S; S.init(MR, DM, F.G, F.wg);
-            pg8::EpiRes E{base, A.out, hmeta, Abuf, part, 1};
+            const bool lastres = od && layer == 1;
+            pg8::EpiRes E{base, lastres ? (float*)(ws + WS_HFIN) : (float*)A.out, hmeta, Abuf, part, 1, o0 ? 1 : 0, lastres ? 1 : 0};
             if (od) pg8::gemm_phase<pg8::EpiRes, pg8::StaticOrder, true, RES_SP2, DFF, DFF, DFF>(F.lds, g, S, E, F.tid);
             else pg8::gemm_phase<pg8::EpiRes, pg8::StaticOrder, true, RES_SP2, DM, DM, DM>(F.lds, g, S, E, F.tid);
-            if (blockIdx.x < 16) {
+            if (blockIdx.x < 16 && !(pq & 1)) {
                 CArgs* am_ = (CArgs*)__builtin_amdgcn_kernarg_segment_ptr(); asm volatile("" : "+s"(am_)); unsigned char* wsm = am_->ws;
                 unsigned zm_; asm volatile("s_mov_b32 %0, 0" : "=s"(zm_));
                 Frame Fm; Fm.tid = (wave_s << 6) | (int)__builtin_amdgcn_mbcnt_hi(~0u, __builtin_amdgcn_mbcnt_lo(~0u, zm_)); asm volatile("" : "+v"(Fm.tid));
```

New measurement: 1.580 ms. 2.1% less time.
